# Kernel tuning notes

Hardware: AMD Instinct MI355X
Metric: run time of the kernel (lower is better)

Reference implementation:

```python
"""Hybrid decoder trunk (Hymba-style parallel head groups) with two causal token mixers.

Each layer is a single mixer sub-layer with DeepNorm post-normalisation and adaLN conditioning:
    shift, scale, gate = split(SiLU(c) @ W_ada + b_ada)
    h   = x * (1 + scale) + shift                           # modulated (already normalised) stream
    P   = h @ W_in  -> [uA | vA | zA | q | k | vB | zB]     # single combined input projection
    yA  = chunked gMLP spatial gating unit (8 groups, 128-position causal chunks)
    yB  = stick-breaking attention (8 heads, strictly causal, 128-query blocks)
    y   = concat(SiLU(zA) * yA, SiLU(zB) * yB) @ W_out       # single output projection
    x   = LayerNorm(alpha * x + gate * y),  alpha = (2*DEPTH)^(1/4)
Inputs: x (BATCH, SEQ, D_MODEL) f32, c (BATCH, D_MODEL) f32, per-layer weights stacked on a DEPTH axis.
Output: (BATCH, SEQ, D_MODEL).
"""
import math
import jax, jax.numpy as jnp
from jax import lax
import numpy as np

D_MODEL = 1024
BATCH = 8
SEQ = 2048
DEPTH = 1

D_MIX = D_MODEL
D_A = D_MIX // 2
D_B = D_MIX - D_A
N_GROUPS_A = 8
GROUP_DIM_A = D_A // N_GROUPS_A
HEAD_DIM = 64
N_HEADS_B = D_B // HEAD_DIM
CHUNK = 128
Q_BLOCK = 128
D_IN_PROJ = 3 * D_A + 4 * D_B
LN_EPS = 1e-5
DEEPNORM_ALPHA = (2.0 * DEPTH) ** 0.25
DEEPNORM_BETA = (8.0 * DEPTH) ** -0.25


def layer_norm(x, g, b):
    xf = x.astype(jnp.float32)
    mu = jnp.mean(xf, axis=-1, keepdims=True)
    var = jnp.mean(jnp.square(xf - mu), axis=-1, keepdims=True)
    y = (xf - mu) * lax.rsqrt(var + LN_EPS) * g.astype(jnp.float32) + b.astype(jnp.float32)
    return y.astype(x.dtype)


def chunked_sgu(u, v, ln_g, ln_b, w_s, b_s):
    """gMLP spatial gating within causal chunks of CHUNK positions.
    u, v: (B, S, D_A) after GELU; w_s: (G, CHUNK, CHUNK); b_s: (G, CHUNK)."""
    bsz, seq, _ = u.shape
    n_chunks = seq // CHUNK
    v = layer_norm(v, ln_g, ln_b)
    v = v.reshape(bsz, n_chunks, CHUNK, N_GROUPS_A, GROUP_DIM_A)
    causal = jnp.tril(jnp.ones((CHUNK, CHUNK), dtype=bool))
    w = jnp.where(causal[None], w_s, 0.0).astype(v.dtype)
    mixed = jnp.einsum('gts,bnsgc->bntgc', w, v) + b_s.T[None, None, :, :, None]
    return u * mixed.reshape(bsz, seq, D_A)


def stick_breaking_attention(q, k, v):
    """Strictly causal stick-breaking attention.
    q, k, v: (B, H, S, Dh). A[t,s] = sigmoid(z_ts) * prod_{s<j<t} (1 - sigmoid(z_tj))."""
    bsz, n_heads, seq, dh = q.shape
    n_blocks = seq // Q_BLOCK
    scale = 1.0 / math.sqrt(dh)
    q_blocks = q.reshape(bsz, n_heads, n_blocks, Q_BLOCK, dh).transpose(2, 0, 1, 3, 4)
    s_pos = jnp.arange(seq)

    def one_block(args):
        qb, blk = args
        z = jnp.einsum('bhtd,bhsd->bhts', qb, k).astype(jnp.float32) * scale
        t_pos = blk * Q_BLOCK + jnp.arange(Q_BLOCK)
        causal = s_pos[None, :] < t_pos[:, None]
        log_beta = jax.nn.log_sigmoid(z)
        log_1m_beta = jnp.where(causal, -jax.nn.softplus(z), 0.0)
        log_stick = lax.cumsum(log_1m_beta, axis=3, reverse=True) - log_1m_beta
        a = jnp.where(causal, jnp.exp(log_beta + log_stick), 0.0).astype(v.dtype)
        return jnp.einsum('bhts,bhsd->bhtd', a, v)

    out = lax.map(one_block, (q_blocks, jnp.arange(n_blocks)))
    return out.transpose(1, 0, 3, 2, 4).reshape(bsz, seq, n_heads * dh)


def setup_inputs(seed: int = 0) -> dict:
    key = jax.random.key(seed)
    ks = jax.random.split(key, 12)
    f32 = jnp.float32
    x = jax.random.normal(ks[0], (BATCH, SEQ, D_MODEL), f32)
    c = jax.random.normal(ks[1], (BATCH, D_MODEL), f32)
    w_ada = jax.random.normal(ks[2], (DEPTH, D_MODEL, 3 * D_MODEL), f32) * (0.5 * D_MODEL ** -0.5)
    b_ada = jax.random.normal(ks[3], (DEPTH, 3 * D_MODEL), f32) * 0.02
    w_in = jax.random.normal(ks[4], (DEPTH, D_MODEL, D_IN_PROJ), f32) * D_MODEL ** -0.5
    sgu_ln_g = 1.0 + 0.05 * jax.random.normal(ks[5], (DEPTH, D_A), f32)
    sgu_ln_b = 0.02 * jax.random.normal(ks[6], (DEPTH, D_A), f32)
    w_spatial = jax.random.normal(ks[7], (DEPTH, N_GROUPS_A, CHUNK, CHUNK), f32) * CHUNK ** -0.5
    b_spatial = 1.0 + 0.1 * jax.random.normal(ks[8], (DEPTH, N_GROUPS_A, CHUNK), f32)
    w_out = jax.random.normal(ks[9], (DEPTH, D_MIX, D_MODEL), f32) * (DEEPNORM_BETA * D_MIX ** -0.5)
    ln_g = 1.0 + 0.05 * jax.random.normal(ks[10], (DEPTH, D_MODEL), f32)
    ln_b = 0.02 * jax.random.normal(ks[11], (DEPTH, D_MODEL), f32)
    return {"x": x, "c": c, "w_ada": w_ada, "b_ada": b_ada, "w_in": w_in,
            "sgu_ln_g": sgu_ln_g, "sgu_ln_b": sgu_ln_b, "w_spatial": w_spatial,
            "b_spatial": b_spatial, "w_out": w_out, "ln_g": ln_g, "ln_b": ln_b}


def reference(x, c, w_ada, b_ada, w_in, sgu_ln_g, sgu_ln_b, w_spatial, b_spatial, w_out, ln_g, ln_b):
    bsz, seq, _ = x.shape
    split_points = np.cumsum([D_A, D_A, D_A, D_B, D_B, D_B])
    silu_c = jax.nn.silu(c)
    for layer in range(DEPTH):
        mod = silu_c @ w_ada[layer] + b_ada[layer]
        shift, scale, gate = jnp.split(mod, 3, axis=-1)
        h = x * (1.0 + scale[:, None, :]) + shift[:, None, :]

        proj = h @ w_in[layer]
        u_a, v_a, z_a, q, k, v_b, z_b = jnp.split(proj, split_points, axis=-1)

        y_a = chunked_sgu(jax.nn.gelu(u_a), jax.nn.gelu(v_a), sgu_ln_g[layer], sgu_ln_b[layer],
                          w_spatial[layer], b_spatial[layer])

        def heads(t):
            return t.reshape(bsz, seq, N_HEADS_B, HEAD_DIM).transpose(0, 2, 1, 3)
        y_b = stick_breaking_attention(heads(q), heads(k), heads(v_b))

        y = jnp.concatenate([jax.nn.silu(z_a) * y_a, jax.nn.silu(z_b) * y_b], axis=-1)
        y = y @ w_out[layer]

        x = layer_norm(DEEPNORM_ALPHA * x + gate[:, None, :] * y, ln_g[layer], ln_b[layer])
    return x
```

## Files before the change

kernel.hip:

```cpp
#include <hip/hip_runtime.h>
#include <hip/hip_cooperative_groups.h>
#include <cstdint>
#include <cstdio>
namespace cg = cooperative_groups;

#ifndef MODE
#define MODE 0
#endif

typedef unsigned short bf16_t;
typedef short bf16x8 __attribute__((ext_vector_type(8)));
typedef _Float16 f16x8 __attribute__((ext_vector_type(8)));
typedef float f32x4 __attribute__((ext_vector_type(4)));
typedef float f32x16 __attribute__((ext_vector_type(16)));
typedef unsigned u32x2 __attribute__((ext_vector_type(2)));
typedef unsigned u32x4 __attribute__((ext_vector_type(4)));

constexpr int D_MODEL = 1024, BATCH = 8, SEQ = 2048, NTOK = BATCH * SEQ;
constexpr int NPROJ = 3584, CHUNK = 128, NGRP = 8, NHEAD = 8;
constexpr int C_U = 0, C_V = 512, C_ZA = 1024, C_Q = 1536, C_K = 2048, C_VB = 2560, C_ZB = 3072;
constexpr float LN_EPS = 1e-5f;
constexpr float ALPHA = 1.189207115002721f;
constexpr float LOG2E = 1.4426950408889634f;
constexpr float QSCALE = 0.125f * LOG2E;
constexpr int NT = 512;
constexpr int LDS_BYTES = 131072 + 16;

__device__ __forceinline__ bf16_t f2bf(float f) { unsigned u = __float_as_uint(f); u += 0x7fffu + ((u >> 16) & 1u); return (bf16_t)(u >> 16); }
__device__ __forceinline__ float bf2f(bf16_t b) { return __uint_as_float(((unsigned)b) << 16); }
__device__ __forceinline__ float bflo(unsigned w) { return __uint_as_float(w << 16); }
__device__ __forceinline__ float bfhi(unsigned w) { return __uint_as_float(w & 0xffff0000u); }
typedef float f32x2_ __attribute__((ext_vector_type(2)));
typedef __bf16 bf16x2_ __attribute__((ext_vector_type(2)));
typedef _Float16 f16x2_ __attribute__((ext_vector_type(2)));
__device__ __forceinline__ unsigned cvt_pk_bf16(float lo, float hi) { f32x2_ v = {lo, hi}; return __builtin_bit_cast(unsigned, __builtin_convertvector(v, bf16x2_)); }
__device__ __forceinline__ unsigned cvt_pk_f16(float lo, float hi) { f32x2_ v = {lo, hi}; return __builtin_bit_cast(unsigned, __builtin_convertvector(v, f16x2_)); }
__device__ __forceinline__ float sigmoidf_(float v) { return __builtin_amdgcn_rcpf(1.0f + __builtin_amdgcn_exp2f(-v * LOG2E)); }
__device__ __forceinline__ float siluf_(float v) { return v * sigmoidf_(v); }
__device__ __forceinline__ float geluf_(float v) { return v * sigmoidf_(1.5957691216057308f * (v + 0.044715f * v * v * v)); }

constexpr size_t OFF_MOD = 0;
constexpr size_t OFF_HB = 1 << 20;
constexpr size_t OFF_WIN = OFF_HB + (size_t)NTOK * D_MODEL * 2;
constexpr size_t OFF_WOUT = OFF_WIN + (size_t)NPROJ * D_MODEL * 2;
constexpr size_t OFF_WSP = OFF_WOUT + (size_t)D_MODEL * D_MODEL * 2;
constexpr size_t OFF_PROJ = OFF_WSP + (size_t)NGRP * CHUNK * CHUNK * 2;
constexpr size_t OFF_Y = OFF_PROJ + (size_t)NTOK * NPROJ * 2;

struct Params {
    const float* x; const float* c; const float* w_ada; const float* b_ada; const float* w_in; const float* sgu_g; const float* sgu_b;
    const float* w_sp; const float* b_sp; const float* w_out; const float* ln_g; const float* ln_b;
    float* out; unsigned char* ws; int phase; int pad;
};


#define XB_TMO      128
#define XB_XCNT(j)  (256  + 64 * (j))
#define XB_XSUB(j)  (1280 + 64 * (j))
#define XB_XGEN(j)  (2304 + 64 * (j))
#define XB_TOP      3328
#define XB_TOPGEN   3392
#define XCD_BAR_WORDS 3456
#define XB_SPIN_CAP (1u << 18)
#define LAS __attribute__((address_space(3)))
__device__ __forceinline__ unsigned xb_ld(unsigned* p)              { return __hip_atomic_load(p, __ATOMIC_RELAXED, __HIP_MEMORY_SCOPE_AGENT); }
__device__ __forceinline__ unsigned xb_add(unsigned* p, unsigned v) { return __hip_atomic_fetch_add(p, v, __ATOMIC_RELAXED, __HIP_MEMORY_SCOPE_AGENT); }
__device__ __forceinline__ unsigned xb_xcc_id() { return (unsigned)__builtin_amdgcn_s_getreg((3 << 11) | 20) & 0xFu; }
#define XB_SPIN(cond, bar) do { unsigned _sp = 0; while (cond) { __builtin_amdgcn_s_sleep(1); \
    if ((++_sp & 255u) == 0u) { if (xb_ld(&(bar)[XB_TMO])) break; if (_sp > XB_SPIN_CAP) { atomicAdd(&(bar)[XB_TMO], 1u); break; } } } } while (0)
struct XcdBarrier { unsigned* bar; unsigned x; volatile LAS unsigned* st; };
__device__ __forceinline__ XcdBarrier xcd_barrier_post(unsigned* bar, volatile LAS unsigned* st) {
    XcdBarrier b; b.bar = bar; b.x = xb_xcc_id(); b.st = st;
    if (threadIdx.x == 0) (void)xb_add(&bar[XB_XCNT(b.x)], 1u);
    return b;
}
__device__ __forceinline__ void xcd_barrier_complete(unsigned* bar, unsigned x, unsigned& nloc, unsigned& nx) {
    const unsigned G = gridDim.x * gridDim.y * gridDim.z;
    unsigned sum, cnt, mine, sp = 0u;
    for (;;) {
        sum = 0u; cnt = 0u; mine = 0u;
#pragma unroll
        for (unsigned j = 0; j < 16; ++j) { const unsigned c = xb_ld(&bar[XB_XCNT(j)]); sum += c; cnt += (c > 0u) ? 1u : 0u; mine = (j == x) ? c : mine; }
        if (sum == G) break;
        __builtin_amdgcn_s_sleep(1);
        if ((++sp & 255u) == 0u) { if (xb_ld(&bar[XB_TMO])) break; if (sp > XB_SPIN_CAP) { atomicAdd(&bar[XB_TMO], 1u); break; } }
    }
    nloc = mine > 0u ? mine : 1u; nx = cnt > 0u ? cnt : 1u;
}
__device__ __forceinline__ void xcd_barrier(const XcdBarrier& b) {
    asm volatile("s_waitcnt vmcnt(0)" ::: "memory");
    __syncthreads();
    if (threadIdx.x == 0) {
        unsigned* bar = b.bar;
        __builtin_amdgcn_s_waitcnt(0);
        unsigned nloc = b.st[0], nx = b.st[1];
        if (nloc == 0u) { xcd_barrier_complete(bar, b.x, nloc, nx); b.st[0] = nloc; b.st[1] = nx; }
        const unsigned old = xb_add(&bar[XB_XSUB(b.x)], 1u);
        const unsigned gen = old / nloc;
        if (old + 1u == (gen + 1u) * nloc) {
            __builtin_amdgcn_fence(__ATOMIC_RELEASE, "agent");
            asm volatile("s_waitcnt vmcnt(0)" ::: "memory");
            const unsigned og = xb_add(&bar[XB_TOP], 1u);
            const unsigned tg = og / nx;
            if (og + 1u == (tg + 1u) * nx) xb_add(&bar[XB_TOPGEN], 1u);
            else XB_SPIN(xb_ld(&bar[XB_TOPGEN]) == tg, bar);
            __builtin_amdgcn_fence(__ATOMIC_ACQUIRE, "agent");
            xb_add(&bar[XB_XGEN(b.x)], 1u);
            asm volatile("s_waitcnt vmcnt(0)" ::: "memory");
        } else {
            XB_SPIN(xb_ld(&bar[XB_XGEN(b.x)]) == gen, bar);
            __builtin_amdgcn_fence(__ATOMIC_ACQUIRE, "agent");
            asm volatile("s_waitcnt vmcnt(0)" ::: "memory");
        }
    }
    __syncthreads();
}
constexpr size_t OFF_BAR = 128 * 1024;

__device__ void p0_prologue(const Params& p, unsigned char* lds) {
    int tid = threadIdx.x; asm volatile("" : "+v"(tid)); const int lane = tid & 63, wave = tid >> 6;
    float* mod = (float*)(p.ws + OFF_MOD);
    float* sc = (float*)lds;
    float* red = (float*)(lds + 32768);
    for (int it = blockIdx.x; it < 96; it += gridDim.x) {
        for (int i = tid; i < 8 * 1024; i += NT) sc[i] = siluf_(p.c[i]);
        __syncthreads();
        const int q = tid & 7, r = tid >> 3; const int c0 = it * 32 + q * 4;
        float acc[8][4];
#pragma unroll
        for (int b = 0; b < 8; ++b) { acc[b][0] = 0.f; acc[b][1] = 0.f; acc[b][2] = 0.f; acc[b][3] = 0.f; }
        f32x4 wv[16];
#pragma unroll
        for (int i = 0; i < 16; ++i) wv[i] = __builtin_nontemporal_load((const f32x4*)(p.w_ada + (size_t)(r + 64 * i) * 3072 + c0));
#pragma unroll
        for (int i = 0; i < 16; ++i) { const int k = r + 64 * i; const f32x4 w = wv[i];
#pragma unroll
            for (int b = 0; b < 8; ++b) { const float s = sc[b * 1024 + k]; acc[b][0] += s * w[0]; acc[b][1] += s * w[1]; acc[b][2] += s * w[2]; acc[b][3] += s * w[3]; } }
#pragma unroll
        for (int b = 0; b < 8; ++b)
#pragma unroll
            for (int j = 0; j < 4; ++j) { float v = acc[b][j]; v += __shfl_xor(v, 8); v += __shfl_xor(v, 16); v += __shfl_xor(v, 32); acc[b][j] = v; }
        if (lane < 8) {
#pragma unroll
            for (int b = 0; b < 8; ++b)
#pragma unroll
                for (int j = 0; j < 4; ++j) red[(wave * 8 + q) * 32 + b * 4 + j] = acc[b][j];
        }
        __syncthreads();
        if (tid < 256) { const int b = tid >> 5, col = tid & 31, qq = col >> 2, j = col & 3; float s = 0.f;
#pragma unroll
            for (int w = 0; w < 8; ++w) s += red[(w * 8 + qq) * 32 + b * 4 + j];
            mod[b * 3072 + it * 32 + col] = s + p.b_ada[it * 32 + col]; }
        __syncthreads();
    }
    float* tb = (float*)(lds + 49152);
    {   const int n4 = tid & 15, kk = tid >> 4;
        f32x4 v0, v1; int tile = blockIdx.x;
        auto tile_src = [&](int tl, const float*& W, bf16_t*& Wt, int& N, int& k0, int& n0) {
            if (tl < 896) { W = p.w_in; Wt = (bf16_t*)(p.ws + OFF_WIN); N = NPROJ; k0 = (tl / 56) * 64; n0 = (tl % 56) * 64; }
            else { const int t2 = tl - 896; W = p.w_out; Wt = (bf16_t*)(p.ws + OFF_WOUT); N = D_MODEL; k0 = (t2 / 16) * 64; n0 = (t2 % 16) * 64; } };
        if (tile < 896 + 256) { const float* W; bf16_t* Wt; int N, k0, n0; tile_src(tile, W, Wt, N, k0, n0);
            v0 = __builtin_nontemporal_load((const f32x4*)(W + (size_t)(k0 + kk) * N + n0 + n4 * 4)); v1 = __builtin_nontemporal_load((const f32x4*)(W + (size_t)(k0 + kk + 32) * N + n0 + n4 * 4)); }
        for (; tile < 896 + 256; tile += gridDim.x) {
            const float* W; bf16_t* Wt; int N, k0, n0; tile_src(tile, W, Wt, N, k0, n0);
            tb[kk * 65 + n4 * 4 + 0] = v0[0]; tb[kk * 65 + n4 * 4 + 1] = v0[1]; tb[kk * 65 + n4 * 4 + 2] = v0[2]; tb[kk * 65 + n4 * 4 + 3] = v0[3];
            tb[(kk + 32) * 65 + n4 * 4 + 0] = v1[0]; tb[(kk + 32) * 65 + n4 * 4 + 1] = v1[1]; tb[(kk + 32) * 65 + n4 * 4 + 2] = v1[2]; tb[(kk + 32) * 65 + n4 * 4 + 3] = v1[3];
            __syncthreads();
            const int nt2 = tile + gridDim.x;
            if (nt2 < 896 + 256) { const float* W2; bf16_t* Wt2; int N2, k02, n02; tile_src(nt2, W2, Wt2, N2, k02, n02);
                v0 = __builtin_nontemporal_load((const f32x4*)(W2 + (size_t)(k02 + kk) * N2 + n02 + n4 * 4)); v1 = __builtin_nontemporal_load((const f32x4*)(W2 + (size_t)(k02 + kk + 32) * N2 + n02 + n4 * 4)); }
            { const int n = tid >> 3, ks = tid & 7; u32x4 o;
              o[0] = cvt_pk_bf16(tb[(ks * 8 + 0) * 65 + n], tb[(ks * 8 + 1) * 65 + n]); o[1] = cvt_pk_bf16(tb[(ks * 8 + 2) * 65 + n], tb[(ks * 8 + 3) * 65 + n]);
              o[2] = cvt_pk_bf16(tb[(ks * 8 + 4) * 65 + n], tb[(ks * 8 + 5) * 65 + n]); o[3] = cvt_pk_bf16(tb[(ks * 8 + 6) * 65 + n], tb[(ks * 8 + 7) * 65 + n]);
              *(u32x4*)(Wt + (size_t)(n0 + n) * D_MODEL + k0 + ks * 8) = o; }
            __syncthreads();
        }
    }
    bf16_t* wsp = (bf16_t*)(p.ws + OFF_WSP);
    for (int i = blockIdx.x * NT + tid; i < NGRP * CHUNK * CHUNK / 8; i += gridDim.x * NT) {
        const int frag = i >> 6, l = i & 63, g = frag >> 5, tt = (frag >> 3) & 3, ks = frag & 7;
        const int t = tt * 32 + (l & 31), s0 = ks * 16 + (l >> 5) * 8; const int e = (g * CHUNK + t) * CHUNK + s0;
        const f32x4 a = *(const f32x4*)(p.w_sp + e), b = *(const f32x4*)(p.w_sp + e + 4);
        float v[8] = {a[0], a[1], a[2], a[3], b[0], b[1], b[2], b[3]};
#pragma unroll
        for (int j = 0; j < 8; ++j) v[j] = (s0 + j <= t) ? v[j] : 0.f;
        u32x4 o; o[0] = cvt_pk_bf16(v[0], v[1]); o[1] = cvt_pk_bf16(v[2], v[3]); o[2] = cvt_pk_bf16(v[4], v[5]); o[3] = cvt_pk_bf16(v[6], v[7]);
        *(u32x4*)(wsp + (size_t)i * 8) = o;
    }
}

__device__ void p_hconv(const Params& p) {
    const float* mod = (const float*)(p.ws + OFF_MOD); bf16_t* hb = (bf16_t*)(p.ws + OFF_HB);
    int tid = threadIdx.x; asm volatile("" : "+v"(tid));
    const size_t stride = (size_t)gridDim.x * NT, total = (size_t)NTOK * D_MODEL / 8;
    for (size_t i0 = (size_t)blockIdx.x * NT + tid; i0 < total; i0 += 4 * stride) {
        f32x4 x0[4], x1[4];
#pragma unroll
        for (int u = 0; u < 4; ++u) { const size_t i = i0 + u * stride; if (i < total) { x0[u] = __builtin_nontemporal_load((const f32x4*)(p.x + i * 8)); x1[u] = __builtin_nontemporal_load((const f32x4*)(p.x + i * 8 + 4)); } }
#pragma unroll
        for (int u = 0; u < 4; ++u) { const size_t i = i0 + u * stride; if (i < total) {
            const size_t e = i * 8; const int col = (int)(e & 1023); const int b = (int)(e >> 21);
            const f32x4 sh0 = *(const f32x4*)(mod + b * 3072 + col), sh1 = *(const f32x4*)(mod + b * 3072 + col + 4);
            const f32x4 sc0 = *(const f32x4*)(mod + b * 3072 + 1024 + col), sc1 = *(const f32x4*)(mod + b * 3072 + 1024 + col + 4);
            const f32x4 h0 = x0[u] * (1.0f + sc0) + sh0, h1 = x1[u] * (1.0f + sc1) + sh1;
            u32x4 o; o[0] = cvt_pk_bf16(h0[0], h0[1]); o[1] = cvt_pk_bf16(h0[2], h0[3]); o[2] = cvt_pk_bf16(h1[0], h1[1]); o[3] = cvt_pk_bf16(h1[2], h1[3]);
            *(u32x4*)(hb + e) = o; } }
    }
}

constexpr int BM = 256, BK = 64, HALF = 128, NXCD = 8, WGM = 8, HT = HALF * BK;
__device__ __forceinline__ int lds_byte(int r, int c) { int st = (r >> 4) * 2 + (c >> 5), rr = r & 15, cc = c & 31, ob = rr * 64 + cc * 2; return st * 1024 + (ob ^ (((ob >> 9) & 1) << 5)); }
__device__ __forceinline__ void stage_rc(int b, int& R, int& C) { int st = b / 1024, sb = b % 1024, swz = sb ^ (((sb >> 9) & 1) << 5); R = (st >> 1) * 16 + swz / 64; C = (st & 1) * 32 + (swz % 64) / 2; }

struct TileOrder {
    int nM, nN, nwg, G, c;
    __device__ void init(int M, int N, int G_, int c_) { nM = M / BM; nN = N / BM; nwg = nM * nN; G = G_; c = c_; }
    __device__ bool next(int i, int& pm, int& pn) const { const long L = (long)i * G + c; if (L >= nwg) return false; map((int)L, pm, pn); return true; }
    __device__ void map(int L, int& pm, int& pn) const {
        int wgid = L; { const int q = nwg / NXCD, r = nwg % NXCD, xcd = wgid % NXCD, off = wgid / NXCD; wgid = (xcd < r ? xcd * (q + 1) : r * (q + 1) + (xcd - r) * q) + off; }
        const int nig = WGM * nN, gid = wgid / nig, fm = gid * WGM, gsz = (nM - fm) < WGM ? (nM - fm) : WGM;
        pm = fm + ((wgid % nig) % gsz); pn = (wgid % nig) / gsz;
    }
};

__device__ __forceinline__ void gemm_tile(const bf16_t* __restrict__ A, const bf16_t* __restrict__ Bt, const int K, const int brow, const int bcol, bf16_t* shm, f32x4 (&acc)[2][2][4][2], const bool half = false) {
#define SA(b, h) (shm + ((b) * 2 + (h)) * HT)
#define SB(b, h) (shm + (4 + (b) * 2 + (h)) * HT)
#define STAGE(P, BASE, br, kt) do { const char* _gb = (const char*)(BASE) + ((size_t)(br) * K + (size_t)(kt) * BK) * 2; \
    for (int _i = 0; _i < 2; ++_i) { int _b = gtx * 16 + _i * 8192; \
      __builtin_amdgcn_global_load_lds((const unsigned*)(_gb + soff[_i]), (__attribute__((address_space(3))) unsigned*)((char*)(P) + _b), 16, 0, 0); } } while (0)
#define LDA(dst, b, h) for (int m = 0; m < 4; ++m) for (int k = 0; k < 2; ++k) \
    dst[m][k] = *reinterpret_cast<const bf16x8*>((char*)SA(b, h) + lds_byte(wr * 64 + m * 16 + fr, k * 32 + fq * 8))
#define LDB(dst, b, h) for (int n = 0; n < 2; ++n) for (int k = 0; k < 2; ++k) \
    dst[n][k] = *reinterpret_cast<const bf16x8*>((char*)SB(b, h) + lds_byte(wc * 32 + n * 16 + fr, k * 32 + fq * 8))
#define MMA(ai, bj, At_, Bt_) do { __builtin_amdgcn_s_setprio(1); \
    for (int m = 0; m < 4; ++m) for (int n = 0; n < 2; ++n) for (int k = 0; k < 2; ++k) \
      acc[ai][bj][m][n] = __builtin_amdgcn_mfma_f32_16x16x32_bf16(Bt_[n][k], At_[m][k], acc[ai][bj][m][n], 0, 0, 0); \
    __builtin_amdgcn_s_setprio(0); } while (0)
#define WAIT_V(n) asm volatile("s_waitcnt vmcnt(" #n ")" ::: "memory")
#define WAIT_L(n) asm volatile("s_waitcnt lgkmcnt(" #n ")" ::: "memory")
#define BAR __builtin_amdgcn_s_barrier()
#define SCHED __builtin_amdgcn_sched_barrier(0)
    int gtx = threadIdx.x; asm volatile("" : "+v"(gtx));
    const int wid = gtx >> 6, lane = gtx & 63, wr = __builtin_amdgcn_readfirstlane(wid >> 2), wc = wid & 3, fr = lane & 15, fq = lane >> 4;
#pragma unroll
    for (int a = 0; a < 2; ++a)
#pragma unroll
        for (int b = 0; b < 2; ++b)
#pragma unroll
            for (int m = 0; m < 4; ++m)
#pragma unroll
                for (int n = 0; n < 2; ++n) acc[a][b][m][n] = (f32x4){0.f, 0.f, 0.f, 0.f};
    bf16x8 At[4][2], B0[2][2], B1[2][2];
    unsigned soff[2];
    for (int _i = 0; _i < 2; ++_i) { int _r, _c; stage_rc(gtx * 16 + _i * 8192, _r, _c); soff[_i] = (unsigned)(_r * K + _c) * 2u; }
    const int nt = K / BK;
    STAGE(SB(0, 0), Bt, bcol, 0); STAGE(SA(0, 0), A, brow, 0);
    STAGE(SB(0, 1), Bt, bcol + HALF, 0); STAGE(SA(0, 1), A, brow + HALF, 0);
    if (wr == 1) BAR;
    WAIT_V(4); BAR;
    STAGE(SB(1, 0), Bt, bcol, 1); STAGE(SA(1, 0), A, brow, 1); STAGE(SB(1, 1), Bt, bcol + HALF, 1);
    WAIT_V(6); BAR;
    for (int t = 0; t < nt - 2; t += 2) {
        LDB(B0, 0, 0); SCHED; LDA(At, 0, 0); STAGE(SA(1, 1), A, brow + HALF, t + 1);
        WAIT_L(8); BAR; WAIT_L(0); MMA(0, 0, At, B0); BAR; SCHED;
        LDB(B1, 0, 1); STAGE(SB(0, 0), Bt, bcol, t + 2);
        BAR; WAIT_L(0); MMA(0, 1, At, B1); BAR;
        if (!half) { LDA(At, 0, 1); } STAGE(SA(0, 0), A, brow, t + 2);
        BAR; WAIT_L(0); if (!half) { MMA(1, 0, At, B0); } BAR; SCHED;
        STAGE(SB(0, 1), Bt, bcol + HALF, t + 2);
        WAIT_V(6); BAR; if (!half) { MMA(1, 1, At, B1); } BAR;
        LDB(B0, 1, 0); SCHED; LDA(At, 1, 0); STAGE(SA(0, 1), A, brow + HALF, t + 2);
        WAIT_L(8); BAR; WAIT_L(0); MMA(0, 0, At, B0); BAR; SCHED;
        LDB(B1, 1, 1); STAGE(SB(1, 0), Bt, bcol, t + 3);
        BAR; WAIT_L(0); MMA(0, 1, At, B1); BAR;
        if (!half) { LDA(At, 1, 1); } STAGE(SA(1, 0), A, brow, t + 3);
        BAR; WAIT_L(0); if (!half) { MMA(1, 0, At, B0); } BAR; SCHED;
        STAGE(SB(1, 1), Bt, bcol + HALF, t + 3);
        WAIT_V(6); BAR; if (!half) { MMA(1, 1, At, B1); } BAR;
    }
    { LDB(B0, 0, 0); LDA(At, 0, 0); STAGE(SA(1, 1), A, brow + HALF, nt - 1);
      BAR; WAIT_L(0); MMA(0, 0, At, B0); BAR;
      LDB(B1, 0, 1); BAR; WAIT_L(0); MMA(0, 1, At, B1); BAR;
      if (!half) { LDA(At, 0, 1); } WAIT_V(4); BAR; WAIT_L(0); if (!half) { MMA(1, 0, At, B0); MMA(1, 1, At, B1); } BAR; }
    { LDB(B0, 1, 0); LDA(At, 1, 0); WAIT_V(2); BAR; WAIT_L(0); MMA(0, 0, At, B0); BAR;
      LDB(B1, 1, 1); WAIT_V(0); BAR; WAIT_L(0); MMA(0, 1, At, B1); BAR;
      if (!half) { LDA(At, 1, 1); } BAR; WAIT_L(0); if (!half) { MMA(1, 0, At, B0); MMA(1, 1, At, B1); } BAR; }
    if (wr == 0) BAR;
#undef SA
#undef SB
#undef STAGE
#undef LDA
#undef LDB
#undef MMA
}

__device__ void p_inproj(const Params& p, unsigned char* lds) {
    const bf16_t* hb = (const bf16_t*)(p.ws + OFF_HB); const bf16_t* winT = (const bf16_t*)(p.ws + OFF_WIN); bf16_t* proj = (bf16_t*)(p.ws + OFF_PROJ);
    TileOrder ord; ord.init(NTOK, NPROJ, gridDim.x, blockIdx.x);
    const int G = gridDim.x, rem = ord.nwg % G, nsplit = (rem > 0 && 2 * rem <= G) ? rem : 0, nfull = ord.nwg - nsplit, nunits = nfull + 2 * nsplit;
    for (int i = 0;; ++i) {
        const int u = i * G + (int)blockIdx.x; if (u >= nunits) break;
        int pm, pn; const bool half = (u >= nfull); const int hsel = half ? ((u - nfull) & 1) : 0;
        ord.map(half ? nfull + ((u - nfull) >> 1) : u, pm, pn);
        f32x4 acc[2][2][4][2];
        gemm_tile(hb, winT, D_MODEL, pm * BM + hsel * HALF, pn * BM, (bf16_t*)lds, acc, half);
        int tx = threadIdx.x; asm volatile("" : "+v"(tx));
        const int wid = tx >> 6, lane = tx & 63, wr = wid >> 2, wc = wid & 3, fr = lane & 15, fq = lane >> 4;
        const int seg = pn >> 1;
#pragma unroll
        for (int ai = 0; ai < 2; ++ai) {
            if (half && ai == 1) break;
#pragma unroll
            for (int m = 0; m < 4; ++m) {
                const int row = pm * BM + hsel * HALF + ai * HALF + wr * 64 + m * 16 + fr;
                bf16_t* rowp = proj + (size_t)row * NPROJ + pn * BM + wc * 32 + fq * 4;
#pragma unroll
                for (int bj = 0; bj < 2; ++bj)
#pragma unroll
                    for (int n = 0; n < 2; ++n) {
                        f32x4 v = acc[ai][bj][m][n];
                        if (seg <= 1) { v[0] = geluf_(v[0]); v[1] = geluf_(v[1]); v[2] = geluf_(v[2]); v[3] = geluf_(v[3]); }
                        else if (seg == 2 || seg == 6) { v[0] = siluf_(v[0]); v[1] = siluf_(v[1]); v[2] = siluf_(v[2]); v[3] = siluf_(v[3]); }
                        else if (seg == 3) { v = v * QSCALE; }
                        u32x2 o; o[0] = cvt_pk_bf16(v[0], v[1]); o[1] = cvt_pk_bf16(v[2], v[3]);
                        *(u32x2*)(rowp + bj * HALF + n * 16) = o;
                    }
            }
        }
        asm volatile("s_waitcnt vmcnt(0)" ::: "memory");
    }
}

constexpr size_t OFF_STATS = 256 * 1024;
__device__ void p_outproj(const Params& p, unsigned char* lds, const XcdBarrier& bar, const bool fused) {
    const bf16_t* yb = (const bf16_t*)(p.ws + OFF_Y); const bf16_t* woutT = (const bf16_t*)(p.ws + OFF_WOUT); const float* mod = (const float*)(p.ws + OFF_MOD);
    TileOrder ord; ord.init(NTOK, D_MODEL, gridDim.x, blockIdx.x);
    for (int i = 0;; ++i) {
        int pm, pn; if (!ord.next(i, pm, pn)) break;
        f32x4 acc[2][2][4][2];
        gemm_tile(yb, woutT, D_MODEL, pm * BM, pn * BM, (bf16_t*)lds, acc);
        int tx = threadIdx.x; asm volatile("" : "+v"(tx));
        const int wid = tx >> 6, lane = tx & 63, wr = wid >> 2, wc = wid & 3, fr = lane & 15, fq = lane >> 4;
        const int b = (pm * BM) / SEQ; const int col0 = pn * BM + wc * 32 + fq * 4;
        {   f32x4 gate[2][2];
#pragma unroll
            for (int bj = 0; bj < 2; ++bj)
#pragma unroll
                for (int n = 0; n < 2; ++n) gate[bj][n] = *(const f32x4*)(mod + b * 3072 + 2048 + col0 + bj * HALF + n * 16);
#pragma unroll
            for (int ai = 0; ai < 2; ++ai) {
                f32x4 xv[4][2][2];
#pragma unroll
                for (int m = 0; m < 4; ++m) { const size_t off = (size_t)(pm * BM + ai * HALF + wr * 64 + m * 16 + fr) * D_MODEL + col0;
#pragma unroll
                    for (int bj = 0; bj < 2; ++bj)
#pragma unroll
                        for (int n = 0; n < 2; ++n) xv[m][bj][n] = __builtin_nontemporal_load((const f32x4*)(p.x + off + bj * HALF + n * 16)); }
#pragma unroll
                for (int m = 0; m < 4; ++m)
#pragma unroll
                    for (int bj = 0; bj < 2; ++bj)
#pragma unroll
                        for (int n = 0; n < 2; ++n) acc[ai][bj][m][n] = xv[m][bj][n] * ALPHA + gate[bj][n] * acc[ai][bj][m][n];
            } }
        if (!fused) {
#pragma unroll
            for (int ai = 0; ai < 2; ++ai)
#pragma unroll
                for (int m = 0; m < 4; ++m) { const size_t off = (size_t)(pm * BM + ai * HALF + wr * 64 + m * 16 + fr) * D_MODEL + col0;
#pragma unroll
                    for (int bj = 0; bj < 2; ++bj)
#pragma unroll
                        for (int n = 0; n < 2; ++n) *(f32x4*)(p.out + off + bj * HALF + n * 16) = acc[ai][bj][m][n]; }
            asm volatile("s_waitcnt vmcnt(0)" ::: "memory");
            continue;
        }
        float* P = (float*)lds;
        float* S = (float*)(lds + 8192);
        float* gstats = (float*)(p.ws + OFF_STATS);
#pragma unroll
        for (int ai = 0; ai < 2; ++ai)
#pragma unroll
            for (int m = 0; m < 4; ++m) { float s1 = 0.f, s2 = 0.f;
#pragma unroll
                for (int bj = 0; bj < 2; ++bj)
#pragma unroll
                    for (int n = 0; n < 2; ++n) { const f32x4 v = acc[ai][bj][m][n]; s1 += (v[0] + v[1]) + (v[2] + v[3]); s2 += (v[0] * v[0] + v[1] * v[1]) + (v[2] * v[2] + v[3] * v[3]); }
                s1 += __shfl_xor(s1, 16); s2 += __shfl_xor(s2, 16); s1 += __shfl_xor(s1, 32); s2 += __shfl_xor(s2, 32);
                if (fq == 0) { const int rl = ai * HALF + wr * 64 + m * 16 + fr; P[(rl * 4 + wc) * 2] = s1; P[(rl * 4 + wc) * 2 + 1] = s2; } }
        __syncthreads();
        if (tx < 256) { const f32x4 a = *(const f32x4*)(P + tx * 8), c2 = *(const f32x4*)(P + tx * 8 + 4);
            float* gp = gstats + ((size_t)(pm * BM + tx) * 4 + pn) * 2; gp[0] = (a[0] + a[2]) + (c2[0] + c2[2]); gp[1] = (a[1] + a[3]) + (c2[1] + c2[3]); }
        xcd_barrier(bar);
        if (tx < 256) { const float* gp = gstats + (size_t)(pm * BM + tx) * 8; const f32x4 a = *(const f32x4*)gp, c2 = *(const f32x4*)(gp + 4);
            const float mean = ((a[0] + a[2]) + (c2[0] + c2[2])) * (1.0f / 1024.f); const float ex2 = ((a[1] + a[3]) + (c2[1] + c2[3])) * (1.0f / 1024.f);
            const float var = fmaxf(ex2 - mean * mean, 0.f); S[tx * 2] = mean; S[tx * 2 + 1] = 1.0f / sqrtf(var + LN_EPS); }
        __syncthreads();
        {   f32x4 gg[2][2], bb[2][2];
#pragma unroll
            for (int bj = 0; bj < 2; ++bj)
#pragma unroll
                for (int n = 0; n < 2; ++n) { gg[bj][n] = *(const f32x4*)(p.ln_g + col0 + bj * HALF + n * 16); bb[bj][n] = *(const f32x4*)(p.ln_b + col0 + bj * HALF + n * 16); }
#pragma unroll
            for (int ai = 0; ai < 2; ++ai)
#pragma unroll
                for (int m = 0; m < 4; ++m) { const int rl = ai * HALF + wr * 64 + m * 16 + fr; const float mean = S[rl * 2], rstd = S[rl * 2 + 1];
                    const size_t off = (size_t)(pm * BM + rl) * D_MODEL + col0;
#pragma unroll
                    for (int bj = 0; bj < 2; ++bj)
#pragma unroll
                        for (int n = 0; n < 2; ++n) __builtin_nontemporal_store((acc[ai][bj][m][n] - mean) * rstd * gg[bj][n] + bb[bj][n], (f32x4*)(p.out + off + bj * HALF + n * 16)); } }
    }
}

constexpr int KROW = 72;
__device__ __forceinline__ float relu_(float x) { int i = __builtin_bit_cast(int, x); i = i > 0 ? i : 0; return __builtin_bit_cast(float, i); }
__device__ __forceinline__ void softplus_pack(const f32x16& z, f16x8 (&lf)[2]) {
    unsigned w[8];
#pragma unroll
    for (int i = 0; i < 8; ++i) {
        const float z0 = z[2 * i], z1 = z[2 * i + 1];
        const float l0 = __builtin_amdgcn_logf(1.0f + __builtin_amdgcn_exp2f(-__builtin_fabsf(z0))), l1 = __builtin_amdgcn_logf(1.0f + __builtin_amdgcn_exp2f(-__builtin_fabsf(z1)));
        w[i] = cvt_pk_f16(relu_(z0) + l0, relu_(z1) + l1);
    }
    u32x4 t0 = {w[0], w[1], w[2], w[3]}, t1 = {w[4], w[5], w[6], w[7]};
    lf[0] = __builtin_bit_cast(f16x8, t0); lf[1] = __builtin_bit_cast(f16x8, t1);
}
__device__ __forceinline__ void expo_pack(const f32x16& z, const f32x16& cum, bf16x8 (&pf)[2]) {
    unsigned w[8];
#pragma unroll
    for (int i = 0; i < 8; ++i) w[i] = cvt_pk_bf16(__builtin_amdgcn_exp2f(z[2 * i] + cum[2 * i]), __builtin_amdgcn_exp2f(z[2 * i + 1] + cum[2 * i + 1]));
    u32x4 t0 = {w[0], w[1], w[2], w[3]}, t1 = {w[4], w[5], w[6], w[7]};
    pf[0] = __builtin_bit_cast(bf16x8, t0); pf[1] = __builtin_bit_cast(bf16x8, t1);
}
__device__ __forceinline__ void exp_pack(const f32x16& e, bf16x8 (&pf)[2]) {
    unsigned w[8];
#pragma unroll
    for (int i = 0; i < 8; ++i) w[i] = cvt_pk_bf16(__builtin_amdgcn_exp2f(e[2 * i]), __builtin_amdgcn_exp2f(e[2 * i + 1]));
    u32x4 t0 = {w[0], w[1], w[2], w[3]}, t1 = {w[4], w[5], w[6], w[7]};
    pf[0] = __builtin_bit_cast(bf16x8, t0); pf[1] = __builtin_bit_cast(bf16x8, t1);
}
__device__ __forceinline__ f32x16 bcast16(float v) { f32x16 r;
#pragma unroll
    for (int i = 0; i < 16; ++i) r[i] = v;
    return r; }

__device__ __forceinline__ void tile_transpose(float* reg, const f32x16& acc, const float add, const int c, const int hh, const int lane, f32x4 (&out)[4]) {
    asm volatile("" ::: "memory");
#pragma unroll
    for (int g4 = 0; g4 < 4; ++g4) { f32x4 v = {acc[4 * g4 + 0] + add, acc[4 * g4 + 1] + add, acc[4 * g4 + 2] + add, acc[4 * g4 + 3] + add}; *(f32x4*)(reg + c * 36 + 8 * g4 + 4 * hh) = v; }
    asm volatile("" ::: "memory");
    const int t = lane >> 1, half = lane & 1;
#pragma unroll
    for (int j = 0; j < 4; ++j) out[j] = *(const f32x4*)(reg + t * 36 + half * 16 + 4 * j);
    asm volatile("" ::: "memory");
}

constexpr int VTROW = 40;
__device__ __forceinline__ void attn_wave_item(const Params& p, unsigned char* lds, const int b, const int h, const int qblk) {
    const bf16_t* proj = (const bf16_t*)(p.ws + OFF_PROJ); bf16_t* yb = (bf16_t*)(p.ws + OFF_Y);
    int tid = threadIdx.x; asm volatile("" : "+v"(tid)); const int lane = tid & 63, wave = __builtin_amdgcn_readfirstlane(tid >> 6), c = lane & 31, hh = lane >> 5;
    bf16_t* Kw = (bf16_t*)(lds + wave * 9728);
    bf16_t* Vt = (bf16_t*)(lds + wave * 9728 + 4608);
    const size_t tokbase = (size_t)b * SEQ; const int tq0 = qblk * 32;
    bf16x8 qf[4];
    { const bf16_t* qp = proj + (tokbase + tq0 + c) * NPROJ + C_Q + h * 64 + hh * 8;
#pragma unroll
      for (int ks = 0; ks < 4; ++ks) qf[ks] = *(const bf16x8*)(qp + ks * 16); }
    f16x8 uf[2];
#pragma unroll
    for (int ks2 = 0; ks2 < 2; ++ks2)
#pragma unroll
        for (int jj = 0; jj < 8; ++jj) { const int key = 16 * ks2 + 8 * (jj >> 2) + 4 * hh + (jj & 3); uf[ks2][jj] = (key >= c) ? (_Float16)-1.0f : (_Float16)0.0f; }
    f32x16 o0 = bcast16(0.f), o1 = bcast16(0.f);
    float R = 0.f;
    const int swr = ((c >> 3) & 3) << 3;
    const int lkey = lane >> 3, lch = lane & 7;
    const bf16_t* kvbase = proj + (tokbase + lkey) * NPROJ + h * 64 + lch * 8;
    u32x4 kreg[4], vreg[4];
#pragma unroll
    for (int j = 0; j < 4; ++j) { const bf16_t* rp = kvbase + (size_t)(tq0 + 8 * j) * NPROJ; kreg[j] = *(const u32x4*)(rp + C_K); vreg[j] = *(const u32x4*)(rp + C_VB); }
#pragma unroll
    for (int ks = 0; ks < 4; ++ks) asm volatile("" : "+v"(qf[ks]));
    for (int ks0 = tq0; ks0 >= 0; ks0 -= 32) {
        asm volatile("" ::: "memory");
#pragma unroll
        for (int j = 0; j < 4; ++j) { const int key = lkey + 8 * j; const int spk = ((key & ~12) | ((key & 4) << 1) | ((key & 8) >> 1)) ^ ((lch & 3) << 3);
            *(u32x4*)(Kw + key * KROW + lch * 8) = kreg[j];
            bf16_t* vp = Vt + (lch * 8) * VTROW + spk;
#pragma unroll
            for (int e = 0; e < 4; ++e) { vp[(2 * e) * VTROW] = (bf16_t)(vreg[j][e] & 0xffffu); vp[(2 * e + 1) * VTROW] = (bf16_t)(vreg[j][e] >> 16); } }
        asm volatile("" ::: "memory");
        if (ks0 >= 32) {
#pragma unroll
            for (int j = 0; j < 4; ++j) { const bf16_t* rp = kvbase + (size_t)(ks0 - 32 + 8 * j) * NPROJ; kreg[j] = *(const u32x4*)(rp + C_K); vreg[j] = *(const u32x4*)(rp + C_VB); }
        }
        f32x16 z = bcast16(0.f);
#pragma unroll
        for (int ks = 0; ks < 4; ++ks) { const bf16x8 kf = *(const bf16x8*)(Kw + c * KROW + ks * 16 + hh * 8); z = __builtin_amdgcn_mfma_f32_32x32x16_bf16(kf, qf[ks], z, 0, 0, 0); }
        if (ks0 == tq0) {
#pragma unroll
            for (int r = 0; r < 16; ++r) { const int sl = (r & 3) + 8 * (r >> 2) + 4 * hh; z[r] = (sl >= c) ? -__builtin_inff() : z[r]; }
        }
        f16x8 lf[2]; softplus_pack(z, lf);
        f32x16 e = z + R;
        e = __builtin_amdgcn_mfma_f32_32x32x16_f16(uf[0], lf[0], e, 0, 0, 0);
        e = __builtin_amdgcn_mfma_f32_32x32x16_f16(uf[1], lf[1], e, 0, 0, 0);
        bf16x8 pf[2]; exp_pack(e, pf);
        { const float z0 = z[0]; const float cum0 = (z0 == -__builtin_inff()) ? R : (e[0] - z0); R = __shfl(cum0, c); }
#pragma unroll
        for (int ks2 = 0; ks2 < 2; ++ks2) {
            const bf16x8 v0 = *(const bf16x8*)(Vt + (c) * VTROW + ((ks2 * 16 + hh * 8) ^ swr)), v1 = *(const bf16x8*)(Vt + (32 + c) * VTROW + ((ks2 * 16 + hh * 8) ^ swr));
            o0 = __builtin_amdgcn_mfma_f32_32x32x16_bf16(v0, pf[ks2], o0, 0, 0, 0); o1 = __builtin_amdgcn_mfma_f32_32x32x16_bf16(v1, pf[ks2], o1, 0, 0, 0);
        }
        if (__builtin_amdgcn_ballot_w64(R > -140.0f) == 0ull) break;
    }
    { float* reg = (float*)(lds + 77824 + wave * 4608);
      const int t = lane >> 1, half = lane & 1; const size_t tok = tokbase + tq0 + t;
      const bf16_t* zp = proj + tok * NPROJ + C_ZB + h * 64 + half * 16; bf16_t* yp = yb + tok * D_MODEL + 512 + h * 64 + half * 16;
      u32x4 zz[2][2];
#pragma unroll
      for (int dt = 0; dt < 2; ++dt) { zz[dt][0] = *(const u32x4*)(zp + dt * 32); zz[dt][1] = *(const u32x4*)(zp + dt * 32 + 8); }
#pragma unroll
      for (int dt = 0; dt < 2; ++dt) { f32x4 ov[4]; tile_transpose(reg, dt ? o1 : o0, 0.f, c, hh, lane, ov);
#pragma unroll
          for (int q = 0; q < 2; ++q) { const u32x4 z4 = zz[dt][q]; const f32x4 a = ov[2 * q], b2 = ov[2 * q + 1]; u32x4 o;
              o[0] = cvt_pk_bf16(bflo(z4[0]) * a[0], bfhi(z4[0]) * a[1]); o[1] = cvt_pk_bf16(bflo(z4[1]) * a[2], bfhi(z4[1]) * a[3]);
              o[2] = cvt_pk_bf16(bflo(z4[2]) * b2[0], bfhi(z4[2]) * b2[1]); o[3] = cvt_pk_bf16(bflo(z4[3]) * b2[2], bfhi(z4[3]) * b2[3]);
              *(u32x4*)(yp + dt * 32 + 8 * q) = o; } } }
}

constexpr int VROW = 136;
__device__ __forceinline__ void sgu_item(const Params& p, unsigned char* lds, const int ch, const int hf) {
    const bf16_t* proj = (const bf16_t*)(p.ws + OFF_PROJ); bf16_t* yb = (bf16_t*)(p.ws + OFF_Y); const bf16_t* wsp = (const bf16_t*)(p.ws + OFF_WSP);
    int tid = threadIdx.x; asm volatile("" : "+v"(tid)); const int lane = tid & 63, wave = __builtin_amdgcn_readfirstlane(tid >> 6), c = lane & 31, hh = lane >> 5;
    float* stats = (float*)(lds + 73728);
    bf16_t* vw = (bf16_t*)(lds + wave * 8704);
    const size_t tok0 = (size_t)ch * CHUNK;
    const int g = hf * 4 + (wave >> 1), ct = wave & 1, ch0 = g * 64 + ct * 32;
    u32x4 vv[2][4];
#pragma unroll
    for (int i = 0; i < 2; ++i) { const bf16_t* vp = proj + (tok0 + lane + 64 * i) * NPROJ + C_V + ch0;
#pragma unroll
        for (int j = 0; j < 4; ++j) vv[i][j] = *(const u32x4*)(vp + 8 * j); }
    bf16x8 wf[20];
#pragma unroll
    for (int tt = 0; tt < 4; ++tt) {
#pragma unroll
        for (int ks = 0; ks < 2 * (tt + 1); ++ks) wf[tt * (tt + 1) + ks] = *(const bf16x8*)(wsp + ((size_t)(((g * 4 + tt) * 8 + ks) * 64 + lane)) * 8); }
    { const int l16 = lane & 15, tq = lane >> 4;
#pragma unroll
      for (int it4 = 0; it4 < 4; ++it4) { const int token = wave * 16 + it4 * 4 + tq; const bf16_t* vp = proj + (tok0 + token) * NPROJ + C_V + l16 * 8; float s1 = 0.f, s2 = 0.f;
          u32x4 w[4];
#pragma unroll
          for (int i = 0; i < 4; ++i) w[i] = *(const u32x4*)(vp + i * 128);
#pragma unroll
          for (int i = 0; i < 4; ++i)
#pragma unroll
              for (int e = 0; e < 4; ++e) { const float a = bflo(w[i][e]), bb = bfhi(w[i][e]); s1 += a + bb; s2 += a * a + bb * bb; }
#pragma unroll
          for (int o = 1; o < 16; o <<= 1) { s1 += __shfl_xor(s1, o); s2 += __shfl_xor(s2, o); }
          const float mean = s1 * (1.0f / 512.f); const float var = fmaxf(s2 * (1.0f / 512.f) - mean * mean, 0.f);
          if (l16 == 0) { stats[token * 2] = mean; stats[token * 2 + 1] = 1.0f / sqrtf(var + LN_EPS); } } }
    __syncthreads();
#pragma unroll
    for (int i = 0; i < 2; ++i) { const int sidx = lane + 64 * i; const float mean = stats[sidx * 2], rstd = stats[sidx * 2 + 1];
#pragma unroll
        for (int j = 0; j < 4; ++j)
#pragma unroll
            for (int e = 0; e < 4; ++e) { const int cl = 8 * j + 2 * e; const unsigned w = vv[i][j][e];
                const float a = (bflo(w) - mean) * rstd * p.sgu_g[ch0 + cl] + p.sgu_b[ch0 + cl], bb = (bfhi(w) - mean) * rstd * p.sgu_g[ch0 + cl + 1] + p.sgu_b[ch0 + cl + 1];
                vw[cl * VROW + sidx] = f2bf(a); vw[(cl + 1) * VROW + sidx] = f2bf(bb); } }
    asm volatile("" ::: "memory");
    const bf16_t* vrow = vw + c * VROW + hh * 8;
    float* reg = (float*)(lds + 74752 + wave * 4608);
#pragma unroll
    for (int tt = 0; tt < 4; ++tt) {
        const float bs = p.b_sp[g * CHUNK + tt * 32 + c];
        const int t2 = lane >> 1, half = lane & 1; const size_t tok = tok0 + tt * 32 + t2;
        const bf16_t* up = proj + tok * NPROJ + C_U + ch0 + half * 16; const bf16_t* zp = proj + tok * NPROJ + C_ZA + ch0 + half * 16; bf16_t* yp = yb + tok * D_MODEL + ch0 + half * 16;
        const u32x4 u0 = *(const u32x4*)(up), u1 = *(const u32x4*)(up + 8), z0 = *(const u32x4*)(zp), z1 = *(const u32x4*)(zp + 8);
        f32x16 acc = bcast16(0.f);
#pragma unroll
        for (int ks = 0; ks < 2 * (tt + 1); ++ks) { const bf16x8 af = *(const bf16x8*)(vrow + ks * 16); acc = __builtin_amdgcn_mfma_f32_32x32x16_bf16(af, wf[tt * (tt + 1) + ks], acc, 0, 0, 0); }
        f32x4 mv[4]; tile_transpose(reg, acc, bs, c, hh, lane, mv);
#pragma unroll
        for (int q = 0; q < 2; ++q) { const u32x4 uu = q ? u1 : u0, zz = q ? z1 : z0; const f32x4 a = mv[2 * q], b2 = mv[2 * q + 1]; u32x4 o;
            o[0] = cvt_pk_bf16(bflo(zz[0]) * bflo(uu[0]) * a[0], bfhi(zz[0]) * bfhi(uu[0]) * a[1]); o[1] = cvt_pk_bf16(bflo(zz[1]) * bflo(uu[1]) * a[2], bfhi(zz[1]) * bfhi(uu[1]) * a[3]);
            o[2] = cvt_pk_bf16(bflo(zz[2]) * bflo(uu[2]) * b2[0], bfhi(zz[2]) * bfhi(uu[2]) * b2[1]); o[3] = cvt_pk_bf16(bflo(zz[3]) * bflo(uu[3]) * b2[2], bfhi(zz[3]) * bfhi(uu[3]) * b2[3]);
            *(u32x4*)(yp + 8 * q) = o; }
    }
    __syncthreads();
}

__device__ void p_mixers(const Params& p, unsigned char* lds) {
    const int wave = __builtin_amdgcn_readfirstlane((int)threadIdx.x >> 6);
    for (int it = blockIdx.x; it < 256; it += gridDim.x) {
        const int xcd = it & 7, slot = it >> 3; const int bh = xcd * 8 + (slot >> 2), pr = slot & 3;
        for (int u = 0; u < 2; ++u) attn_wave_item(p, lds, bh >> 3, bh & 7, (u ? pr : 7 - pr) * 8 + wave);
    }
    __syncthreads();
    for (int it = blockIdx.x; it < 256; it += gridDim.x) sgu_item(p, lds, it >> 1, it & 1);
}

__device__ void p_ln(const Params& p) {
    int tid = threadIdx.x; asm volatile("" : "+v"(tid)); const int lane = tid & 63, wave = tid >> 6;
    for (int row = blockIdx.x * 8 + wave; row < NTOK; row += gridDim.x * 8) {
        float* rp = p.out + (size_t)row * D_MODEL; f32x4 v[4]; float s = 0.f;
#pragma unroll
        for (int j = 0; j < 4; ++j) { v[j] = *(const f32x4*)(rp + lane * 4 + 256 * j); s += (v[j][0] + v[j][1]) + (v[j][2] + v[j][3]); }
#pragma unroll
        for (int o = 32; o; o >>= 1) s += __shfl_xor(s, o);
        const float mu = s * (1.0f / 1024.f); float q = 0.f;
#pragma unroll
        for (int j = 0; j < 4; ++j) { const f32x4 d = v[j] - mu; q += (d[0] * d[0] + d[1] * d[1]) + (d[2] * d[2] + d[3] * d[3]); }
#pragma unroll
        for (int o = 32; o; o >>= 1) q += __shfl_xor(q, o);
        const float rstd = 1.0f / sqrtf(q * (1.0f / 1024.f) + LN_EPS);
#pragma unroll
        for (int j = 0; j < 4; ++j) { const int col = lane * 4 + 256 * j; const f32x4 g = *(const f32x4*)(p.ln_g + col), bb = *(const f32x4*)(p.ln_b + col);
            *(f32x4*)(rp + col) = (v[j] - mu) * rstd * g + bb; }
    }
}

#if MODE == 0
__global__ void __launch_bounds__(NT, 2) mega(Params p) {
    extern __shared__ __attribute__((aligned(16))) unsigned char lds[];
    volatile LAS unsigned* st = (volatile LAS unsigned*)((LAS unsigned char*)lds + 131072);
    if (threadIdx.x == 0) { st[0] = 0u; st[1] = 0u; st[2] = 0u; st[3] = 0u; }
    __syncthreads();
    const XcdBarrier bar = xcd_barrier_post((unsigned*)(p.ws + OFF_BAR), st);
    if (p.pad == 0x7fffffff) cg::this_grid().sync();
    p0_prologue(p, lds); xcd_barrier(bar);
    p_hconv(p); xcd_barrier(bar);
    p_inproj(p, lds); xcd_barrier(bar);
    p_mixers(p, lds); xcd_barrier(bar);
    const bool fused = (gridDim.x == 256);
    p_outproj(p, lds, bar, fused);
    if (!fused) { xcd_barrier(bar); p_ln(p); }
}
#else
__global__ void __launch_bounds__(NT, 2) mega(Params p) { extern __shared__ __attribute__((aligned(16))) unsigned char lds[]; p0_prologue(p, lds); }
__global__ void __launch_bounds__(NT, 2) k_ph1(Params p) { p_hconv(p); }
__global__ void __launch_bounds__(NT, 2) k_ph2(Params p) { extern __shared__ __attribute__((aligned(16))) unsigned char lds[]; p_inproj(p, lds); }
__global__ void __launch_bounds__(NT, 2) k_ph3(Params p) { extern __shared__ __attribute__((aligned(16))) unsigned char lds[]; p_mixers(p, lds); }
__global__ void __launch_bounds__(NT, 2) k_ph4(Params p) { extern __shared__ __attribute__((aligned(16))) unsigned char lds[]; XcdBarrier bar{}; p_outproj(p, lds, bar, false); }
__global__ void __launch_bounds__(NT, 2) k_ph5(Params p) { p_ln(p); }
#endif

extern "C" void kernel_launch(void* const* d_in, const int* in_sizes, int n_in, void* d_out, int out_size, void* d_ws, size_t ws_size, hipStream_t stream) {
    static int grid_blocks = 0;
    if (!grid_blocks) {
        int dev = 0, cus = 0, per_cu = 0;
        (void)hipGetDevice(&dev);
        (void)hipDeviceGetAttribute(&cus, hipDeviceAttributeMultiprocessorCount, dev);
        if (hipFuncSetAttribute((const void*)mega, hipFuncAttributeMaxDynamicSharedMemorySize, LDS_BYTES) != hipSuccess) fprintf(stderr, "hipFuncSetAttribute failed\n");
        if (hipOccupancyMaxActiveBlocksPerMultiprocessor(&per_cu, (const void*)mega, NT, LDS_BYTES) != hipSuccess || per_cu < 1) { fprintf(stderr, "occupancy query: %d\n", per_cu); per_cu = 1; }
        (void)hipGetLastError();
        if (per_cu > 1) per_cu = 1;
        grid_blocks = cus * per_cu;
    }
    Params p{};
    p.x = (const float*)d_in[0]; p.c = (const float*)d_in[1]; p.w_ada = (const float*)d_in[2]; p.b_ada = (const float*)d_in[3]; p.w_in = (const float*)d_in[4];
    p.sgu_g = (const float*)d_in[5]; p.sgu_b = (const float*)d_in[6]; p.w_sp = (const float*)d_in[7]; p.b_sp = (const float*)d_in[8]; p.w_out = (const float*)d_in[9];
    p.ln_g = (const float*)d_in[10]; p.ln_b = (const float*)d_in[11]; p.out = (float*)d_out; p.ws = (unsigned char*)d_ws; p.phase = 0; p.pad = 0;
#if MODE == 0
    (void)hipMemsetAsync((char*)d_ws + OFF_BAR, 0, XCD_BAR_WORDS * 4, stream);
    void* args[] = {&p};
    hipError_t e = hipLaunchCooperativeKernel((const void*)mega, dim3(grid_blocks), dim3(NT), args, LDS_BYTES, stream);
    if (e != hipSuccess) fprintf(stderr, "cooperative launch failed: %s (grid %d)\n", hipGetErrorString(e), grid_blocks);
#else
    hipFuncSetAttribute((const void*)k_ph2, hipFuncAttributeMaxDynamicSharedMemorySize, LDS_BYTES);
    hipFuncSetAttribute((const void*)k_ph3, hipFuncAttributeMaxDynamicSharedMemorySize, LDS_BYTES);
    hipFuncSetAttribute((const void*)k_ph4, hipFuncAttributeMaxDynamicSharedMemorySize, LDS_BYTES);
    hipLaunchKernelGGL(mega, dim3(grid_blocks), dim3(NT), LDS_BYTES, stream, p);
    hipLaunchKernelGGL(k_ph1, dim3(grid_blocks), dim3(NT), 0, stream, p);
    hipLaunchKernelGGL(k_ph2, dim3(grid_blocks), dim3(NT), LDS_BYTES, stream, p);
    hipLaunchKernelGGL(k_ph3, dim3(grid_blocks), dim3(NT), LDS_BYTES, stream, p);
    hipLaunchKernelGGL(k_ph4, dim3(grid_blocks), dim3(NT), LDS_BYTES, stream, p);
    hipLaunchKernelGGL(k_ph5, dim3(grid_blocks), dim3(NT), 0, stream, p);
#endif
}
```

Baseline: 321.4 us.

## Persistent pipelined GEMM, fused LN stats, interleaved mixers, self-resetting barrier

Several independent changes. The GEMM tile routine becomes a persistent scheduler that prefetches the next tile's operands during the current tile's last k-steps. SGU LayerNorm statistics are now read from a precomputed workspace buffer instead of being recomputed per chunk. Attention and SGU work are interleaved per wave, dropping block-wide syncs, and V is transposed with ds_read_tr instructions. Weight transposition is double-buffered with a rebalanced tile assignment, and the barrier state moves to a device global that resets itself at kernel exit, replacing the per-launch memset. This adds complexity and relies on the exit reset for correctness across launches.

```diff
diff --git a/kernel.hip b/kernel.hip
--- a/kernel.hip
+++ b/kernel.hip
@@ -38,6 +38,11 @@
 __device__ __forceinline__ float sigmoidf_(float v) { return __builtin_amdgcn_rcpf(1.0f + __builtin_amdgcn_exp2f(-v * LOG2E)); }
 __device__ __forceinline__ float siluf_(float v) { return v * sigmoidf_(v); }
 __device__ __forceinline__ float geluf_(float v) { return v * sigmoidf_(1.5957691216057308f * (v + 0.044715f * v * v * v)); }
+typedef float f32x2v __attribute__((ext_vector_type(2)));
+__device__ __forceinline__ f32x2v gelu2_(f32x2v v) { const f32x2v u = v * ((v * v) * 0.044715f + 1.0f); const f32x2v t = u * (-1.5957691216057308f * LOG2E);
+    f32x2v e; e.x = __builtin_amdgcn_exp2f(t.x); e.y = __builtin_amdgcn_exp2f(t.y); const f32x2v d = e + 1.0f; f32x2v r; r.x = __builtin_amdgcn_rcpf(d.x); r.y = __builtin_amdgcn_rcpf(d.y); return v * r; }
+__device__ __forceinline__ f32x2v silu2_(f32x2v v) { const f32x2v t = v * (-LOG2E);
+    f32x2v e; e.x = __builtin_amdgcn_exp2f(t.x); e.y = __builtin_amdgcn_exp2f(t.y); const f32x2v d = e + 1.0f; f32x2v r; r.x = __builtin_amdgcn_rcpf(d.x); r.y = __builtin_amdgcn_rcpf(d.y); return v * r; }
 
 constexpr size_t OFF_MOD = 0;
 constexpr size_t OFF_HB = 1 << 20;
@@ -46,6 +51,7 @@
 constexpr size_t OFF_WSP = OFF_WOUT + (size_t)D_MODEL * D_MODEL * 2;
 constexpr size_t OFF_PROJ = OFF_WSP + (size_t)NGRP * CHUNK * CHUNK * 2;
 constexpr size_t OFF_Y = OFF_PROJ + (size_t)NTOK * NPROJ * 2;
+constexpr size_t OFF_VST = OFF_Y + (size_t)NTOK * D_MODEL * 2;
 
 struct Params {
     const float* x; const float* c; const float* w_ada; const float* b_ada; const float* w_in; const float* sgu_g; const float* sgu_b;
@@ -115,7 +121,21 @@
     }
     __syncthreads();
 }
-constexpr size_t OFF_BAR = 128 * 1024;
+#define XB_EXIT 64
+__device__ unsigned g_bar[XCD_BAR_WORDS];
+__device__ __forceinline__ void xcd_barrier_retire(unsigned* bar) {
+    __syncthreads();
+    if (threadIdx.x == 0) {
+        const unsigned G = gridDim.x * gridDim.y * gridDim.z;
+        if (xb_add(&bar[XB_EXIT], 1u) == G - 1u) {
+            __hip_atomic_store(&bar[XB_TMO], 0u, __ATOMIC_RELAXED, __HIP_MEMORY_SCOPE_AGENT);
+            for (int j = 0; j < 16; ++j) { __hip_atomic_store(&bar[XB_XCNT(j)], 0u, __ATOMIC_RELAXED, __HIP_MEMORY_SCOPE_AGENT); __hip_atomic_store(&bar[XB_XSUB(j)], 0u, __ATOMIC_RELAXED, __HIP_MEMORY_SCOPE_AGENT);
+                                           __hip_atomic_store(&bar[XB_XGEN(j)], 0u, __ATOMIC_RELAXED, __HIP_MEMORY_SCOPE_AGENT); }
+            __hip_atomic_store(&bar[XB_TOP], 0u, __ATOMIC_RELAXED, __HIP_MEMORY_SCOPE_AGENT); __hip_atomic_store(&bar[XB_TOPGEN], 0u, __ATOMIC_RELAXED, __HIP_MEMORY_SCOPE_AGENT);
+            __hip_atomic_store(&bar[XB_EXIT], 0u, __ATOMIC_RELAXED, __HIP_MEMORY_SCOPE_AGENT);
+        }
+    }
+}
 
 __device__ void p0_prologue(const Params& p, unsigned char* lds) {
     int tid = threadIdx.x; asm volatile("" : "+v"(tid)); const int lane = tid & 63, wave = tid >> 6;
@@ -155,26 +175,34 @@
     }
     float* tb = (float*)(lds + 49152);
     {   const int n4 = tid & 15, kk = tid >> 4;
-        f32x4 v0, v1; int tile = blockIdx.x;
+        f32x4 v0, v1;
+        const int G = gridDim.x, bx = blockIdx.x, nh = (G > 96) ? G - 96 : 0, r1 = (nh > 0 && 5 * nh <= 896 + 256) ? 5 : 0, T1 = r1 * nh;
+        auto my_tile = [&](int k) -> int { if (bx >= 96) { if (k < r1) return (bx - 96) + k * nh; k -= r1; } return T1 + bx + k * G; };
         auto tile_src = [&](int tl, const float*& W, bf16_t*& Wt, int& N, int& k0, int& n0) {
             if (tl < 896) { W = p.w_in; Wt = (bf16_t*)(p.ws + OFF_WIN); N = NPROJ; k0 = (tl / 56) * 64; n0 = (tl % 56) * 64; }
             else { const int t2 = tl - 896; W = p.w_out; Wt = (bf16_t*)(p.ws + OFF_WOUT); N = D_MODEL; k0 = (t2 / 16) * 64; n0 = (t2 % 16) * 64; } };
-        if (tile < 896 + 256) { const float* W; bf16_t* Wt; int N, k0, n0; tile_src(tile, W, Wt, N, k0, n0);
-            v0 = __builtin_nontemporal_load((const f32x4*)(W + (size_t)(k0 + kk) * N + n0 + n4 * 4)); v1 = __builtin_nontemporal_load((const f32x4*)(W + (size_t)(k0 + kk + 32) * N + n0 + n4 * 4)); }
-        for (; tile < 896 + 256; tile += gridDim.x) {
-            const float* W; bf16_t* Wt; int N, k0, n0; tile_src(tile, W, Wt, N, k0, n0);
-            tb[kk * 65 + n4 * 4 + 0] = v0[0]; tb[kk * 65 + n4 * 4 + 1] = v0[1]; tb[kk * 65 + n4 * 4 + 2] = v0[2]; tb[kk * 65 + n4 * 4 + 3] = v0[3];
-            tb[(kk + 32) * 65 + n4 * 4 + 0] = v1[0]; tb[(kk + 32) * 65 + n4 * 4 + 1] = v1[1]; tb[(kk + 32) * 65 + n4 * 4 + 2] = v1[2]; tb[(kk + 32) * 65 + n4 * 4 + 3] = v1[3];
-            __syncthreads();
-            const int nt2 = tile + gridDim.x;
-            if (nt2 < 896 + 256) { const float* W2; bf16_t* Wt2; int N2, k02, n02; tile_src(nt2, W2, Wt2, N2, k02, n02);
-                v0 = __builtin_nontemporal_load((const f32x4*)(W2 + (size_t)(k02 + kk) * N2 + n02 + n4 * 4)); v1 = __builtin_nontemporal_load((const f32x4*)(W2 + (size_t)(k02 + kk + 32) * N2 + n02 + n4 * 4)); }
-            { const int n = tid >> 3, ks = tid & 7; u32x4 o;
-              o[0] = cvt_pk_bf16(tb[(ks * 8 + 0) * 65 + n], tb[(ks * 8 + 1) * 65 + n]); o[1] = cvt_pk_bf16(tb[(ks * 8 + 2) * 65 + n], tb[(ks * 8 + 3) * 65 + n]);
-              o[2] = cvt_pk_bf16(tb[(ks * 8 + 4) * 65 + n], tb[(ks * 8 + 5) * 65 + n]); o[3] = cvt_pk_bf16(tb[(ks * 8 + 6) * 65 + n], tb[(ks * 8 + 7) * 65 + n]);
-              *(u32x4*)(Wt + (size_t)(n0 + n) * D_MODEL + k0 + ks * 8) = o; }
-            __syncthreads();
-        }
+        f32x4 w0, w1;
+#define TP_LOAD(R0, R1, TL) do { if ((TL) < 896 + 256) { const float* W_; bf16_t* Wt_; int N_, k0_, n0_; tile_src((TL), W_, Wt_, N_, k0_, n0_); \
+            R0 = __builtin_nontemporal_load((const f32x4*)(W_ + (size_t)(k0_ + kk) * N_ + n0_ + n4 * 4)); R1 = __builtin_nontemporal_load((const f32x4*)(W_ + (size_t)(k0_ + kk + 32) * N_ + n0_ + n4 * 4)); } } while (0)
+#define TP_BODY(R0, R1, TL, TLNEXT) do { const float* W; bf16_t* Wt; int N, k0, n0; tile_src((TL), W, Wt, N, k0, n0); \
+            tb[kk * 65 + n4 * 4 + 0] = R0[0]; tb[kk * 65 + n4 * 4 + 1] = R0[1]; tb[kk * 65 + n4 * 4 + 2] = R0[2]; tb[kk * 65 + n4 * 4 + 3] = R0[3]; \
+            tb[(kk + 32) * 65 + n4 * 4 + 0] = R1[0]; tb[(kk + 32) * 65 + n4 * 4 + 1] = R1[1]; tb[(kk + 32) * 65 + n4 * 4 + 2] = R1[2]; tb[(kk + 32) * 65 + n4 * 4 + 3] = R1[3]; \
+            __syncthreads(); \
+            TP_LOAD(R0, R1, (TLNEXT)); \
+            { const int n = tid >> 3, ks = tid & 7; u32x4 o; \
+              o[0] = cvt_pk_bf16(tb[(ks * 8 + 0) * 65 + n], tb[(ks * 8 + 1) * 65 + n]); o[1] = cvt_pk_bf16(tb[(ks * 8 + 2) * 65 + n], tb[(ks * 8 + 3) * 65 + n]); \
+              o[2] = cvt_pk_bf16(tb[(ks * 8 + 4) * 65 + n], tb[(ks * 8 + 5) * 65 + n]); o[3] = cvt_pk_bf16(tb[(ks * 8 + 6) * 65 + n], tb[(ks * 8 + 7) * 65 + n]); \
+              *(u32x4*)(Wt + (size_t)(n0 + n) * D_MODEL + k0 + ks * 8) = o; } \
+            __syncthreads(); } while (0)
+        TP_LOAD(v0, v1, my_tile(0)); TP_LOAD(w0, w1, my_tile(1));
+        for (int kidx = 0;; kidx += 2) {
+            const int ta = my_tile(kidx); if (ta >= 896 + 256) break;
+            TP_BODY(v0, v1, ta, my_tile(kidx + 2));
+            const int tb2 = my_tile(kidx + 1); if (tb2 >= 896 + 256) break;
+            TP_BODY(w0, w1, tb2, my_tile(kidx + 3));
+        }
+#undef TP_LOAD
+#undef TP_BODY
     }
     bf16_t* wsp = (bf16_t*)(p.ws + OFF_WSP);
     for (int i = blockIdx.x * NT + tid; i < NGRP * CHUNK * CHUNK / 8; i += gridDim.x * NT) {
@@ -223,26 +251,40 @@
     }
 };
 
-__device__ __forceinline__ void gemm_tile(const bf16_t* __restrict__ A, const bf16_t* __restrict__ Bt, const int K, const int brow, const int bcol, bf16_t* shm, f32x4 (&acc)[2][2][4][2], const bool half = false) {
-#define SA(b, h) (shm + ((b) * 2 + (h)) * HT)
-#define SB(b, h) (shm + (4 + (b) * 2 + (h)) * HT)
-#define STAGE(P, BASE, br, kt) do { const char* _gb = (const char*)(BASE) + ((size_t)(br) * K + (size_t)(kt) * BK) * 2; \
-    for (int _i = 0; _i < 2; ++_i) { int _b = gtx * 16 + _i * 8192; \
-      __builtin_amdgcn_global_load_lds((const unsigned*)(_gb + soff[_i]), (__attribute__((address_space(3))) unsigned*)((char*)(P) + _b), 16, 0, 0); } } while (0)
-#define LDA(dst, b, h) for (int m = 0; m < 4; ++m) for (int k = 0; k < 2; ++k) \
-    dst[m][k] = *reinterpret_cast<const bf16x8*>((char*)SA(b, h) + lds_byte(wr * 64 + m * 16 + fr, k * 32 + fq * 8))
-#define LDB(dst, b, h) for (int n = 0; n < 2; ++n) for (int k = 0; k < 2; ++k) \
-    dst[n][k] = *reinterpret_cast<const bf16x8*>((char*)SB(b, h) + lds_byte(wc * 32 + n * 16 + fr, k * 32 + fq * 8))
-#define MMA(ai, bj, At_, Bt_) do { __builtin_amdgcn_s_setprio(1); \
-    for (int m = 0; m < 4; ++m) for (int n = 0; n < 2; ++n) for (int k = 0; k < 2; ++k) \
-      acc[ai][bj][m][n] = __builtin_amdgcn_mfma_f32_16x16x32_bf16(Bt_[n][k], At_[m][k], acc[ai][bj][m][n], 0, 0, 0); \
-    __builtin_amdgcn_s_setprio(0); } while (0)
-#define WAIT_V(n) asm volatile("s_waitcnt vmcnt(" #n ")" ::: "memory")
-#define WAIT_L(n) asm volatile("s_waitcnt lgkmcnt(" #n ")" ::: "memory")
-#define BAR __builtin_amdgcn_s_barrier()
-#define SCHED __builtin_amdgcn_sched_barrier(0)
+struct GUnit { int pm, pn, half, hsel; };
+constexpr int HTB = HALF * BK * 2;
+template <class Epi, class Sched>
+__device__ __forceinline__ void gemm_phase(LAS unsigned char* lds, const bf16_t* __restrict__ Ag, const bf16_t* __restrict__ Btg, const Sched& S, const Epi& E) {
+    constexpr int K = D_MODEL, nt = K / BK;
     int gtx = threadIdx.x; asm volatile("" : "+v"(gtx));
-    const int wid = gtx >> 6, lane = gtx & 63, wr = __builtin_amdgcn_readfirstlane(wid >> 2), wc = wid & 3, fr = lane & 15, fq = lane >> 4;
+    const int wid = __builtin_amdgcn_readfirstlane(gtx >> 6), lane = gtx & 63, wr = wid >> 2, wc = wid & 3, fr = lane & 15, fq = lane >> 4;
+    unsigned voff[2], voffB[2];
+#pragma unroll
+    for (int i = 0; i < 2; ++i) { int R, C; stage_rc(gtx * 16 + i * 8192, R, C); voff[i] = (unsigned)(R * K + C) * 2u;
+        const int rho = R & 31, nn = rho >> 4, ii = rho & 15, p32 = 8 * (ii >> 2) + 4 * nn + (ii & 3);
+        const int Rg = Epi::PERM ? ((R >> 5) * 64 + p32) : R;
+        voffB[i] = (unsigned)(Rg * K + C) * 2u; }
+    constexpr size_t bstep = Epi::PERM ? (size_t)32 * K * 2 : (size_t)HALF * K * 2;
+    constexpr size_t kstep = (size_t)(BK * 2), hstep = (size_t)HALF * K * 2, tstep = 2 * hstep;
+    const unsigned ldsw = (unsigned)wid * 1024u;
+    const int aoff = lds_byte(wr * 64 + fr, fq * 8), boff = lds_byte(wc * 32 + fr, fq * 8);
+#define PG8_SA(b, h) (((b) * 2 + (h)) * HTB)
+#define PG8_SB(b, h) ((4 + (b) * 2 + (h)) * HTB)
+#define PG8_STAGE_(bufoff, gbase, vo) do { _Pragma("unroll") for (int _i = 0; _i < 2; ++_i) \
+        __builtin_amdgcn_global_load_lds((const unsigned*)((const char*)(gbase) + (vo)[_i]), (LAS unsigned*)(lds + (bufoff) + ldsw + _i * 8192), 16, 0, 0); } while (0)
+#define PG8_STAGE(bufoff, gbase) PG8_STAGE_(bufoff, gbase, voff)
+#define PG8_STAGEB(bufoff, gbase, h) PG8_STAGE_(bufoff, (gbase) + (h) * bstep, voffB)
+#define PG8_LDA(dst, b, h) do { _Pragma("unroll") for (int m = 0; m < 4; ++m) _Pragma("unroll") for (int k = 0; k < 2; ++k) dst[m][k] = *(const LAS bf16x8*)(lds + PG8_SA(b, h) + aoff + m * 2048 + k * 1024); } while (0)
+#define PG8_LDB(dst, b, h) do { _Pragma("unroll") for (int n = 0; n < 2; ++n) _Pragma("unroll") for (int k = 0; k < 2; ++k) dst[n][k] = *(const LAS bf16x8*)(lds + PG8_SB(b, h) + boff + n * 2048 + k * 1024); } while (0)
+#define PG8_MMA(ai, bj, At, Bt) do { __builtin_amdgcn_s_setprio(1); _Pragma("unroll") for (int m = 0; m < 4; ++m) _Pragma("unroll") for (int n = 0; n < 2; ++n) _Pragma("unroll") for (int k = 0; k < 2; ++k) \
+        acc[ai][bj][m][n] = __builtin_amdgcn_mfma_f32_16x16x32_bf16(Bt[n][k], At[m][k], acc[ai][bj][m][n], 0, 0, 0); __builtin_amdgcn_s_setprio(0); } while (0)
+#define PG8_WAIT_V(n) asm volatile("s_waitcnt vmcnt(" #n ")" ::: "memory")
+#define PG8_WAIT_L(n) asm volatile("s_waitcnt lgkmcnt(" #n ")" ::: "memory")
+#define PG8_BAR __builtin_amdgcn_s_barrier()
+#define PG8_SCHED __builtin_amdgcn_sched_barrier(0)
+    GUnit cur, nxt; int ui = 0;
+    if (!S.next(0, cur)) return;
+    f32x4 acc[2][2][4][2];
 #pragma unroll
     for (int a = 0; a < 2; ++a)
 #pragma unroll
@@ -252,61 +294,76 @@
 #pragma unroll
                 for (int n = 0; n < 2; ++n) acc[a][b][m][n] = (f32x4){0.f, 0.f, 0.f, 0.f};
     bf16x8 At[4][2], B0[2][2], B1[2][2];
-    unsigned soff[2];
-    for (int _i = 0; _i < 2; ++_i) { int _r, _c; stage_rc(gtx * 16 + _i * 8192, _r, _c); soff[_i] = (unsigned)(_r * K + _c) * 2u; }
-    const int nt = K / BK;
-    STAGE(SB(0, 0), Bt, bcol, 0); STAGE(SA(0, 0), A, brow, 0);
-    STAGE(SB(0, 1), Bt, bcol + HALF, 0); STAGE(SA(0, 1), A, brow + HALF, 0);
-    if (wr == 1) BAR;
-    WAIT_V(4); BAR;
-    STAGE(SB(1, 0), Bt, bcol, 1); STAGE(SA(1, 0), A, brow, 1); STAGE(SB(1, 1), Bt, bcol + HALF, 1);
-    WAIT_V(6); BAR;
-    for (int t = 0; t < nt - 2; t += 2) {
-        LDB(B0, 0, 0); SCHED; LDA(At, 0, 0); STAGE(SA(1, 1), A, brow + HALF, t + 1);
-        WAIT_L(8); BAR; WAIT_L(0); MMA(0, 0, At, B0); BAR; SCHED;
-        LDB(B1, 0, 1); STAGE(SB(0, 0), Bt, bcol, t + 2);
-        BAR; WAIT_L(0); MMA(0, 1, At, B1); BAR;
-        if (!half) { LDA(At, 0, 1); } STAGE(SA(0, 0), A, brow, t + 2);
-        BAR; WAIT_L(0); if (!half) { MMA(1, 0, At, B0); } BAR; SCHED;
-        STAGE(SB(0, 1), Bt, bcol + HALF, t + 2);
-        WAIT_V(6); BAR; if (!half) { MMA(1, 1, At, B1); } BAR;
-        LDB(B0, 1, 0); SCHED; LDA(At, 1, 0); STAGE(SA(0, 1), A, brow + HALF, t + 2);
-        WAIT_L(8); BAR; WAIT_L(0); MMA(0, 0, At, B0); BAR; SCHED;
-        LDB(B1, 1, 1); STAGE(SB(1, 0), Bt, bcol, t + 3);
-        BAR; WAIT_L(0); MMA(0, 1, At, B1); BAR;
-        if (!half) { LDA(At, 1, 1); } STAGE(SA(1, 0), A, brow, t + 3);
-        BAR; WAIT_L(0); if (!half) { MMA(1, 0, At, B0); } BAR; SCHED;
-        STAGE(SB(1, 1), Bt, bcol + HALF, t + 3);
-        WAIT_V(6); BAR; if (!half) { MMA(1, 1, At, B1); } BAR;
-    }
-    { LDB(B0, 0, 0); LDA(At, 0, 0); STAGE(SA(1, 1), A, brow + HALF, nt - 1);
-      BAR; WAIT_L(0); MMA(0, 0, At, B0); BAR;
-      LDB(B1, 0, 1); BAR; WAIT_L(0); MMA(0, 1, At, B1); BAR;
-      if (!half) { LDA(At, 0, 1); } WAIT_V(4); BAR; WAIT_L(0); if (!half) { MMA(1, 0, At, B0); MMA(1, 1, At, B1); } BAR; }
-    { LDB(B0, 1, 0); LDA(At, 1, 0); WAIT_V(2); BAR; WAIT_L(0); MMA(0, 0, At, B0); BAR;
-      LDB(B1, 1, 1); WAIT_V(0); BAR; WAIT_L(0); MMA(0, 1, At, B1); BAR;
-      if (!half) { LDA(At, 1, 1); } BAR; WAIT_L(0); if (!half) { MMA(1, 0, At, B0); MMA(1, 1, At, B1); } BAR; }
-    if (wr == 0) BAR;
-#undef SA
-#undef SB
-#undef STAGE
-#undef LDA
-#undef LDB
-#undef MMA
-}
-
-__device__ void p_inproj(const Params& p, unsigned char* lds) {
-    const bf16_t* hb = (const bf16_t*)(p.ws + OFF_HB); const bf16_t* winT = (const bf16_t*)(p.ws + OFF_WIN); bf16_t* proj = (bf16_t*)(p.ws + OFF_PROJ);
-    TileOrder ord; ord.init(NTOK, NPROJ, gridDim.x, blockIdx.x);
-    const int G = gridDim.x, rem = ord.nwg % G, nsplit = (rem > 0 && 2 * rem <= G) ? rem : 0, nfull = ord.nwg - nsplit, nunits = nfull + 2 * nsplit;
-    for (int i = 0;; ++i) {
-        const int u = i * G + (int)blockIdx.x; if (u >= nunits) break;
-        int pm, pn; const bool half = (u >= nfull); const int hsel = half ? ((u - nfull) & 1) : 0;
-        ord.map(half ? nfull + ((u - nfull) >> 1) : u, pm, pn);
-        f32x4 acc[2][2][4][2];
-        gemm_tile(hb, winT, D_MODEL, pm * BM + hsel * HALF, pn * BM, (bf16_t*)lds, acc, half);
+    const char* cA = (const char*)Ag + (size_t)cur.pm * tstep + (size_t)cur.hsel * hstep; const char* cB = (const char*)Btg + (size_t)cur.pn * tstep;
+    PG8_STAGEB(PG8_SB(0, 0), cB, 0); PG8_STAGEB(PG8_SB(0, 1), cB, 1); PG8_STAGE(PG8_SA(0, 0), cA); PG8_STAGE(PG8_SA(0, 1), cA + hstep);
+    if (wr == 1) PG8_BAR;
+    PG8_WAIT_V(2); PG8_BAR;
+    PG8_STAGEB(PG8_SB(1, 0), cB + kstep, 0); PG8_STAGE(PG8_SA(1, 0), cA + kstep); PG8_STAGEB(PG8_SB(1, 1), cB + kstep, 1);
+    PG8_WAIT_V(6); PG8_BAR;
+    for (;;) {
+        const bool has_next = S.next(ui + 1, nxt);
+        const char* nA = has_next ? (const char*)Ag + (size_t)nxt.pm * tstep + (size_t)nxt.hsel * hstep : cA; const char* nB = has_next ? (const char*)Btg + (size_t)nxt.pn * tstep : cB;
+        const bool full = !cur.half;
+        for (int t = 0; t < nt; t += 2) {
+            const bool last = (t == nt - 2);
+            const char* a1 = cA + (size_t)(t + 1) * kstep;
+            const char* a2 = last ? nA : cA + (size_t)(t + 2) * kstep; const char* b2 = last ? nB : cB + (size_t)(t + 2) * kstep;
+            const char* a3 = a2 + kstep; const char* b3 = b2 + kstep;
+            PG8_LDB(B0, 0, 0); PG8_LDB(B1, 0, 1); PG8_SCHED; PG8_LDA(At, 0, 0); PG8_STAGE(PG8_SA(1, 1), a1 + hstep);
+            PG8_WAIT_V(8); PG8_WAIT_L(0); PG8_BAR; PG8_MMA(0, 0, At, B0); PG8_MMA(0, 1, At, B1); PG8_BAR; PG8_SCHED;
+            if (full) { PG8_LDA(At, 0, 1); } PG8_STAGEB(PG8_SB(0, 0), b2, 0); PG8_STAGEB(PG8_SB(0, 1), b2, 1); PG8_STAGE(PG8_SA(0, 0), a2);
+            PG8_WAIT_V(8); PG8_WAIT_L(0); PG8_BAR; if (full) { PG8_MMA(1, 0, At, B0); PG8_MMA(1, 1, At, B1); } PG8_BAR; PG8_SCHED;
+            PG8_LDB(B0, 1, 0); PG8_LDB(B1, 1, 1); PG8_SCHED; PG8_LDA(At, 1, 0); PG8_STAGE(PG8_SA(0, 1), a2 + hstep);
+            PG8_WAIT_V(8); PG8_WAIT_L(0); PG8_BAR; PG8_MMA(0, 0, At, B0); PG8_MMA(0, 1, At, B1); PG8_BAR; PG8_SCHED;
+            if (full) { PG8_LDA(At, 1, 1); } PG8_STAGEB(PG8_SB(1, 0), b3, 0); PG8_STAGEB(PG8_SB(1, 1), b3, 1); PG8_STAGE(PG8_SA(1, 0), a3);
+            PG8_WAIT_V(8); PG8_WAIT_L(0); PG8_BAR; if (full) { PG8_MMA(1, 0, At, B0); PG8_MMA(1, 1, At, B1); } PG8_BAR; PG8_SCHED;
+        }
+        if (wr == 0) PG8_BAR;
+        E(acc, cur);
+        if (!has_next) break;
+#pragma unroll
+        for (int a = 0; a < 2; ++a)
+#pragma unroll
+            for (int b = 0; b < 2; ++b)
+#pragma unroll
+                for (int m = 0; m < 4; ++m)
+#pragma unroll
+                    for (int n = 0; n < 2; ++n) acc[a][b][m][n] = (f32x4){0.f, 0.f, 0.f, 0.f};
+        cur = nxt; cA = nA; cB = nB; ++ui;
+        if (wr == 1) PG8_BAR;
+    }
+    PG8_WAIT_V(0);
+    PG8_BAR;
+#undef PG8_SA
+#undef PG8_SB
+#undef PG8_STAGE
+#undef PG8_STAGEB
+#undef PG8_STAGE_
+#undef PG8_LDA
+#undef PG8_LDB
+#undef PG8_MMA
+#undef PG8_WAIT_V
+#undef PG8_WAIT_L
+#undef PG8_BAR
+#undef PG8_SCHED
+}
+
+struct InprojSched {
+    TileOrder ord; int G, c, nfull, nunits;
+    __device__ void init(int G_, int c_) { ord.init(NTOK, NPROJ, G_, c_); G = G_; c = c_; const int rem = ord.nwg % G, nsplit = (rem > 0 && 2 * rem <= G) ? rem : 0; nfull = ord.nwg - nsplit; nunits = nfull + 2 * nsplit; }
+    __device__ bool next(int i, GUnit& u) const {
+        const int L = i * G + c; if (L >= nunits) return false;
+        u.half = (L >= nfull) ? 1 : 0; u.hsel = u.half ? ((L - nfull) & 1) : 0;
+        ord.map(u.half ? nfull + ((L - nfull) >> 1) : L, u.pm, u.pn); return true;
+    }
+};
+struct EpiInproj {
+    static constexpr bool PERM = true;
+    bf16_t* proj; float* vstb;
+    __device__ __forceinline__ void operator()(const f32x4 (&acc)[2][2][4][2], const GUnit& u) const {
         int tx = threadIdx.x; asm volatile("" : "+v"(tx));
         const int wid = tx >> 6, lane = tx & 63, wr = wid >> 2, wc = wid & 3, fr = lane & 15, fq = lane >> 4;
+        const int pm = u.pm, pn = u.pn, hsel = u.hsel; const bool half = u.half != 0;
         const int seg = pn >> 1;
 #pragma unroll
         for (int ai = 0; ai < 2; ++ai) {
@@ -314,32 +371,48 @@
 #pragma unroll
             for (int m = 0; m < 4; ++m) {
                 const int row = pm * BM + hsel * HALF + ai * HALF + wr * 64 + m * 16 + fr;
-                bf16_t* rowp = proj + (size_t)row * NPROJ + pn * BM + wc * 32 + fq * 4;
-#pragma unroll
-                for (int bj = 0; bj < 2; ++bj)
+                bf16_t* rowp = proj + (size_t)row * NPROJ + pn * BM + wc * 64 + fq * 8;
+                float s1 = 0.f, s2 = 0.f;
+#pragma unroll
+                for (int bj = 0; bj < 2; ++bj) {
+                    u32x4 o4;
 #pragma unroll
                     for (int n = 0; n < 2; ++n) {
                         f32x4 v = acc[ai][bj][m][n];
-                        if (seg <= 1) { v[0] = geluf_(v[0]); v[1] = geluf_(v[1]); v[2] = geluf_(v[2]); v[3] = geluf_(v[3]); }
-                        else if (seg == 2 || seg == 6) { v[0] = siluf_(v[0]); v[1] = siluf_(v[1]); v[2] = siluf_(v[2]); v[3] = siluf_(v[3]); }
+                        if (seg <= 1) { const f32x2v a = gelu2_((f32x2v){v[0], v[1]}), b2 = gelu2_((f32x2v){v[2], v[3]}); v = (f32x4){a.x, a.y, b2.x, b2.y}; }
+                        else if (seg == 2 || seg == 6) { const f32x2v a = silu2_((f32x2v){v[0], v[1]}), b2 = silu2_((f32x2v){v[2], v[3]}); v = (f32x4){a.x, a.y, b2.x, b2.y}; }
                         else if (seg == 3) { v = v * QSCALE; }
-                        u32x2 o; o[0] = cvt_pk_bf16(v[0], v[1]); o[1] = cvt_pk_bf16(v[2], v[3]);
-                        *(u32x2*)(rowp + bj * HALF + n * 16) = o;
+                        const unsigned o0 = cvt_pk_bf16(v[0], v[1]), o1 = cvt_pk_bf16(v[2], v[3]);
+                        o4[2 * n] = o0; o4[2 * n + 1] = o1;
+                        if (seg == 1) {
+                            const float a0 = bflo(o0), a1 = bfhi(o0), a2 = bflo(o1), a3 = bfhi(o1);
+                            s1 += (a0 + a1) + (a2 + a3); s2 += (a0 * a0 + a1 * a1) + (a2 * a2 + a3 * a3); }
                     }
+                    *(u32x4*)(rowp + bj * 32) = o4;
+                }
+                if (seg == 1) {
+                    s1 += __shfl_xor(s1, 16); s2 += __shfl_xor(s2, 16); s1 += __shfl_xor(s1, 32); s2 += __shfl_xor(s2, 32);
+                    if (fq == 0) { float* vst = vstb + ((size_t)row * 8 + (pn & 1) * 4 + wc) * 2; vst[0] = s1; vst[1] = s2; }
+                }
             }
         }
-        asm volatile("s_waitcnt vmcnt(0)" ::: "memory");
-    }
+    }
+};
+__device__ void p_inproj(const Params& p, unsigned char* lds) {
+    InprojSched S; S.init(gridDim.x, blockIdx.x);
+    EpiInproj E{(bf16_t*)(p.ws + OFF_PROJ), (float*)(p.ws + OFF_VST)};
+    gemm_phase<EpiInproj, InprojSched>((LAS unsigned char*)lds, (const bf16_t*)(p.ws + OFF_HB), (const bf16_t*)(p.ws + OFF_WIN), S, E);
 }
 
 constexpr size_t OFF_STATS = 256 * 1024;
-__device__ void p_outproj(const Params& p, unsigned char* lds, const XcdBarrier& bar, const bool fused) {
-    const bf16_t* yb = (const bf16_t*)(p.ws + OFF_Y); const bf16_t* woutT = (const bf16_t*)(p.ws + OFF_WOUT); const float* mod = (const float*)(p.ws + OFF_MOD);
-    TileOrder ord; ord.init(NTOK, D_MODEL, gridDim.x, blockIdx.x);
-    for (int i = 0;; ++i) {
-        int pm, pn; if (!ord.next(i, pm, pn)) break;
-        f32x4 acc[2][2][4][2];
-        gemm_tile(yb, woutT, D_MODEL, pm * BM, pn * BM, (bf16_t*)lds, acc);
+struct OutprojSched { TileOrder ord;
+    __device__ void init(int G_, int c_) { ord.init(NTOK, D_MODEL, G_, c_); }
+    __device__ bool next(int i, GUnit& u) const { if (!ord.next(i, u.pm, u.pn)) return false; u.half = 0; u.hsel = 0; return true; } };
+struct EpiOutproj {
+    static constexpr bool PERM = false;
+    const float* x; float* out; const float* ln_g; const float* ln_b; unsigned char* ws; unsigned char* lds; const XcdBarrier* bar; bool fused;
+    __device__ __forceinline__ void operator()(f32x4 (&acc)[2][2][4][2], const GUnit& u) const {
+        const float* mod = (const float*)(ws + OFF_MOD); const int pm = u.pm, pn = u.pn;
         int tx = threadIdx.x; asm volatile("" : "+v"(tx));
         const int wid = tx >> 6, lane = tx & 63, wr = wid >> 2, wc = wid & 3, fr = lane & 15, fq = lane >> 4;
         const int b = (pm * BM) / SEQ; const int col0 = pn * BM + wc * 32 + fq * 4;
@@ -348,37 +421,32 @@
             for (int bj = 0; bj < 2; ++bj)
 #pragma unroll
                 for (int n = 0; n < 2; ++n) gate[bj][n] = *(const f32x4*)(mod + b * 3072 + 2048 + col0 + bj * HALF + n * 16);
-#pragma unroll
-            for (int ai = 0; ai < 2; ++ai) {
-                f32x4 xv[4][2][2];
+            f32x4 xa[4][2][2], xb[1][2][2];
+#define XLOAD(dst, ai_, m_) do { const size_t off_ = (size_t)(pm * BM + (ai_) * HALF + wr * 64 + (m_) * 16 + fr) * D_MODEL + col0; \
+                _Pragma("unroll") for (int bj = 0; bj < 2; ++bj) _Pragma("unroll") for (int n = 0; n < 2; ++n) dst[bj][n] = __builtin_nontemporal_load((const f32x4*)(x + off_ + bj * HALF + n * 16)); } while (0)
+#define XFMA(src, ai_, m_) do { _Pragma("unroll") for (int bj = 0; bj < 2; ++bj) _Pragma("unroll") for (int n = 0; n < 2; ++n) acc[ai_][bj][m_][n] = src[bj][n] * ALPHA + gate[bj][n] * acc[ai_][bj][m_][n]; } while (0)
+            XLOAD(xa[0], 0, 0); XLOAD(xa[1], 0, 1); XLOAD(xa[2], 0, 2); XLOAD(xa[3], 0, 3); XLOAD(xb[0], 1, 0);
+            XFMA(xa[0], 0, 0); XFMA(xa[1], 0, 1); XFMA(xa[2], 0, 2); XFMA(xa[3], 0, 3);
+            XLOAD(xa[0], 1, 1); XLOAD(xa[1], 1, 2); XLOAD(xa[2], 1, 3);
+            XFMA(xb[0], 1, 0); XFMA(xa[0], 1, 1); XFMA(xa[1], 1, 2); XFMA(xa[2], 1, 3);
+#undef XLOAD
+#undef XFMA
+        }
+        if (!fused) {
+#pragma unroll
+            for (int ai = 0; ai < 2; ++ai)
 #pragma unroll
                 for (int m = 0; m < 4; ++m) { const size_t off = (size_t)(pm * BM + ai * HALF + wr * 64 + m * 16 + fr) * D_MODEL + col0;
 #pragma unroll
                     for (int bj = 0; bj < 2; ++bj)
 #pragma unroll
-                        for (int n = 0; n < 2; ++n) xv[m][bj][n] = __builtin_nontemporal_load((const f32x4*)(p.x + off + bj * HALF + n * 16)); }
-#pragma unroll
-                for (int m = 0; m < 4; ++m)
-#pragma unroll
-                    for (int bj = 0; bj < 2; ++bj)
-#pragma unroll
-                        for (int n = 0; n < 2; ++n) acc[ai][bj][m][n] = xv[m][bj][n] * ALPHA + gate[bj][n] * acc[ai][bj][m][n];
-            } }
-        if (!fused) {
-#pragma unroll
-            for (int ai = 0; ai < 2; ++ai)
-#pragma unroll
-                for (int m = 0; m < 4; ++m) { const size_t off = (size_t)(pm * BM + ai * HALF + wr * 64 + m * 16 + fr) * D_MODEL + col0;
-#pragma unroll
-                    for (int bj = 0; bj < 2; ++bj)
-#pragma unroll
-                        for (int n = 0; n < 2; ++n) *(f32x4*)(p.out + off + bj * HALF + n * 16) = acc[ai][bj][m][n]; }
-            asm volatile("s_waitcnt vmcnt(0)" ::: "memory");
-            continue;
-        }
+                        for (int n = 0; n < 2; ++n) *(f32x4*)(out + off + bj * HALF + n * 16) = acc[ai][bj][m][n]; }
+            return;
+        }
+        asm volatile("s_waitcnt vmcnt(0)" ::: "memory"); __syncthreads();
         float* P = (float*)lds;
         float* S = (float*)(lds + 8192);
-        float* gstats = (float*)(p.ws + OFF_STATS);
+        float* gstats = (float*)(ws + OFF_STATS);
 #pragma unroll
         for (int ai = 0; ai < 2; ++ai)
 #pragma unroll
@@ -392,7 +460,7 @@
         __syncthreads();
         if (tx < 256) { const f32x4 a = *(const f32x4*)(P + tx * 8), c2 = *(const f32x4*)(P + tx * 8 + 4);
             float* gp = gstats + ((size_t)(pm * BM + tx) * 4 + pn) * 2; gp[0] = (a[0] + a[2]) + (c2[0] + c2[2]); gp[1] = (a[1] + a[3]) + (c2[1] + c2[3]); }
-        xcd_barrier(bar);
+        xcd_barrier(*bar);
         if (tx < 256) { const float* gp = gstats + (size_t)(pm * BM + tx) * 8; const f32x4 a = *(const f32x4*)gp, c2 = *(const f32x4*)(gp + 4);
             const float mean = ((a[0] + a[2]) + (c2[0] + c2[2])) * (1.0f / 1024.f); const float ex2 = ((a[1] + a[3]) + (c2[1] + c2[3])) * (1.0f / 1024.f);
             const float var = fmaxf(ex2 - mean * mean, 0.f); S[tx * 2] = mean; S[tx * 2 + 1] = 1.0f / sqrtf(var + LN_EPS); }
@@ -401,7 +469,7 @@
 #pragma unroll
             for (int bj = 0; bj < 2; ++bj)
 #pragma unroll
-                for (int n = 0; n < 2; ++n) { gg[bj][n] = *(const f32x4*)(p.ln_g + col0 + bj * HALF + n * 16); bb[bj][n] = *(const f32x4*)(p.ln_b + col0 + bj * HALF + n * 16); }
+                for (int n = 0; n < 2; ++n) { gg[bj][n] = *(const f32x4*)(ln_g + col0 + bj * HALF + n * 16); bb[bj][n] = *(const f32x4*)(ln_b + col0 + bj * HALF + n * 16); }
 #pragma unroll
             for (int ai = 0; ai < 2; ++ai)
 #pragma unroll
@@ -410,8 +478,13 @@
 #pragma unroll
                     for (int bj = 0; bj < 2; ++bj)
 #pragma unroll
-                        for (int n = 0; n < 2; ++n) __builtin_nontemporal_store((acc[ai][bj][m][n] - mean) * rstd * gg[bj][n] + bb[bj][n], (f32x4*)(p.out + off + bj * HALF + n * 16)); } }
-    }
+                        for (int n = 0; n < 2; ++n) __builtin_nontemporal_store((acc[ai][bj][m][n] - mean) * rstd * gg[bj][n] + bb[bj][n], (f32x4*)(out + off + bj * HALF + n * 16)); } }
+    }
+};
+__device__ void p_outproj(const Params& p, unsigned char* lds, const XcdBarrier& bar, const bool fused) {
+    OutprojSched S; S.init(gridDim.x, blockIdx.x);
+    EpiOutproj E{p.x, p.out, p.ln_g, p.ln_b, p.ws, lds, &bar, fused};
+    gemm_phase<EpiOutproj, OutprojSched>((LAS unsigned char*)lds, (const bf16_t*)(p.ws + OFF_Y), (const bf16_t*)(p.ws + OFF_WOUT), S, E);
 }
 
 constexpr int KROW = 72;
@@ -457,12 +530,14 @@
     asm volatile("" ::: "memory");
 }
 
+constexpr int WAVE_LDS = 14336;
+typedef short s16x4 __attribute__((ext_vector_type(4)));
 constexpr int VTROW = 40;
 __device__ __forceinline__ void attn_wave_item(const Params& p, unsigned char* lds, const int b, const int h, const int qblk) {
     const bf16_t* proj = (const bf16_t*)(p.ws + OFF_PROJ); bf16_t* yb = (bf16_t*)(p.ws + OFF_Y);
     int tid = threadIdx.x; asm volatile("" : "+v"(tid)); const int lane = tid & 63, wave = __builtin_amdgcn_readfirstlane(tid >> 6), c = lane & 31, hh = lane >> 5;
-    bf16_t* Kw = (bf16_t*)(lds + wave * 9728);
-    bf16_t* Vt = (bf16_t*)(lds + wave * 9728 + 4608);
+    bf16_t* Kw = (bf16_t*)(lds + wave * WAVE_LDS);
+    LAS unsigned char* Vw = (LAS unsigned char*)lds + wave * WAVE_LDS + 4608;
     const size_t tokbase = (size_t)b * SEQ; const int tq0 = qblk * 32;
     bf16x8 qf[4];
     { const bf16_t* qp = proj + (tokbase + tq0 + c) * NPROJ + C_Q + h * 64 + hh * 8;
@@ -475,7 +550,10 @@
         for (int jj = 0; jj < 8; ++jj) { const int key = 16 * ks2 + 8 * (jj >> 2) + 4 * hh + (jj & 3); uf[ks2][jj] = (key >= c) ? (_Float16)-1.0f : (_Float16)0.0f; }
     f32x16 o0 = bcast16(0.f), o1 = bcast16(0.f);
     float R = 0.f;
-    const int swr = ((c >> 3) & 3) << 3;
+    unsigned troff[2];
+    { const int blk = (lane >> 4) & 1, q = (lane & 15) >> 2, pp = lane & 3, sw = (q >> 1) & 1;
+#pragma unroll
+      for (int dt = 0; dt < 2; ++dt) troff[dt] = (unsigned)((4 * hh + q) * 128 + 64 * (dt ^ sw) + 16 * (2 * blk + (pp >> 1)) + 8 * (pp & 1)); }
     const int lkey = lane >> 3, lch = lane & 7;
     const bf16_t* kvbase = proj + (tokbase + lkey) * NPROJ + h * 64 + lch * 8;
     u32x4 kreg[4], vreg[4];
@@ -486,11 +564,9 @@
     for (int ks0 = tq0; ks0 >= 0; ks0 -= 32) {
         asm volatile("" ::: "memory");
 #pragma unroll
-        for (int j = 0; j < 4; ++j) { const int key = lkey + 8 * j; const int spk = ((key & ~12) | ((key & 4) << 1) | ((key & 8) >> 1)) ^ ((lch & 3) << 3);
+        for (int j = 0; j < 4; ++j) { const int key = lkey + 8 * j;
             *(u32x4*)(Kw + key * KROW + lch * 8) = kreg[j];
-            bf16_t* vp = Vt + (lch * 8) * VTROW + spk;
-#pragma unroll
-            for (int e = 0; e < 4; ++e) { vp[(2 * e) * VTROW] = (bf16_t)(vreg[j][e] & 0xffffu); vp[(2 * e + 1) * VTROW] = (bf16_t)(vreg[j][e] >> 16); } }
+            *(LAS u32x4*)(Vw + key * 128 + 16 * (lch ^ (((key >> 1) & 1) << 2))) = vreg[j]; }
         asm volatile("" ::: "memory");
         if (ks0 >= 32) {
 #pragma unroll
@@ -508,15 +584,18 @@
         e = __builtin_amdgcn_mfma_f32_32x32x16_f16(uf[0], lf[0], e, 0, 0, 0);
         e = __builtin_amdgcn_mfma_f32_32x32x16_f16(uf[1], lf[1], e, 0, 0, 0);
         bf16x8 pf[2]; exp_pack(e, pf);
-        { const float z0 = z[0]; const float cum0 = (z0 == -__builtin_inff()) ? R : (e[0] - z0); R = __shfl(cum0, c); }
+        { const float z0 = z[0]; const float cum0 = (z0 == -__builtin_inff()) ? R : (e[0] - z0); const auto rr = __builtin_amdgcn_permlane32_swap(__float_as_uint(cum0), __float_as_uint(cum0), false, false);
+          R = __uint_as_float(rr[0]); }
 #pragma unroll
         for (int ks2 = 0; ks2 < 2; ++ks2) {
-            const bf16x8 v0 = *(const bf16x8*)(Vt + (c) * VTROW + ((ks2 * 16 + hh * 8) ^ swr)), v1 = *(const bf16x8*)(Vt + (32 + c) * VTROW + ((ks2 * 16 + hh * 8) ^ swr));
+            const s16x4 t00 = __builtin_amdgcn_ds_read_tr16_b64_v4i16((LAS s16x4*)(Vw + troff[0] + ks2 * 2048)), t01 = __builtin_amdgcn_ds_read_tr16_b64_v4i16((LAS s16x4*)(Vw + troff[0] + ks2 * 2048 + 1024));
+            const s16x4 t10 = __builtin_amdgcn_ds_read_tr16_b64_v4i16((LAS s16x4*)(Vw + troff[1] + ks2 * 2048)), t11 = __builtin_amdgcn_ds_read_tr16_b64_v4i16((LAS s16x4*)(Vw + troff[1] + ks2 * 2048 + 1024));
+            const bf16x8 v0 = {t00[0], t00[1], t00[2], t00[3], t01[0], t01[1], t01[2], t01[3]}, v1 = {t10[0], t10[1], t10[2], t10[3], t11[0], t11[1], t11[2], t11[3]};
             o0 = __builtin_amdgcn_mfma_f32_32x32x16_bf16(v0, pf[ks2], o0, 0, 0, 0); o1 = __builtin_amdgcn_mfma_f32_32x32x16_bf16(v1, pf[ks2], o1, 0, 0, 0);
         }
         if (__builtin_amdgcn_ballot_w64(R > -140.0f) == 0ull) break;
     }
-    { float* reg = (float*)(lds + 77824 + wave * 4608);
+    { float* reg = (float*)(lds + wave * WAVE_LDS + 9728);
       const int t = lane >> 1, half = lane & 1; const size_t tok = tokbase + tq0 + t;
       const bf16_t* zp = proj + tok * NPROJ + C_ZB + h * 64 + half * 16; bf16_t* yp = yb + tok * D_MODEL + 512 + h * 64 + half * 16;
       u32x4 zz[2][2];
@@ -535,37 +614,24 @@
 __device__ __forceinline__ void sgu_item(const Params& p, unsigned char* lds, const int ch, const int hf) {
     const bf16_t* proj = (const bf16_t*)(p.ws + OFF_PROJ); bf16_t* yb = (bf16_t*)(p.ws + OFF_Y); const bf16_t* wsp = (const bf16_t*)(p.ws + OFF_WSP);
     int tid = threadIdx.x; asm volatile("" : "+v"(tid)); const int lane = tid & 63, wave = __builtin_amdgcn_readfirstlane(tid >> 6), c = lane & 31, hh = lane >> 5;
-    float* stats = (float*)(lds + 73728);
-    bf16_t* vw = (bf16_t*)(lds + wave * 8704);
+    bf16_t* vw = (bf16_t*)(lds + wave * WAVE_LDS);
     const size_t tok0 = (size_t)ch * CHUNK;
     const int g = hf * 4 + (wave >> 1), ct = wave & 1, ch0 = g * 64 + ct * 32;
-    u32x4 vv[2][4];
-#pragma unroll
-    for (int i = 0; i < 2; ++i) { const bf16_t* vp = proj + (tok0 + lane + 64 * i) * NPROJ + C_V + ch0;
-#pragma unroll
-        for (int j = 0; j < 4; ++j) vv[i][j] = *(const u32x4*)(vp + 8 * j); }
+    u32x4 vv[2][4]; f32x4 st[2][4];
+#pragma unroll
+    for (int i = 0; i < 2; ++i) { const bf16_t* vp = proj + (tok0 + lane + 64 * i) * NPROJ + C_V + ch0; const float* sp = (const float*)(p.ws + OFF_VST) + (tok0 + lane + 64 * i) * 16;
+#pragma unroll
+        for (int j = 0; j < 4; ++j) { vv[i][j] = *(const u32x4*)(vp + 8 * j); st[i][j] = *(const f32x4*)(sp + 4 * j); } }
     bf16x8 wf[20];
 #pragma unroll
     for (int tt = 0; tt < 4; ++tt) {
 #pragma unroll
         for (int ks = 0; ks < 2 * (tt + 1); ++ks) wf[tt * (tt + 1) + ks] = *(const bf16x8*)(wsp + ((size_t)(((g * 4 + tt) * 8 + ks) * 64 + lane)) * 8); }
-    { const int l16 = lane & 15, tq = lane >> 4;
-#pragma unroll
-      for (int it4 = 0; it4 < 4; ++it4) { const int token = wave * 16 + it4 * 4 + tq; const bf16_t* vp = proj + (tok0 + token) * NPROJ + C_V + l16 * 8; float s1 = 0.f, s2 = 0.f;
-          u32x4 w[4];
-#pragma unroll
-          for (int i = 0; i < 4; ++i) w[i] = *(const u32x4*)(vp + i * 128);
-#pragma unroll
-          for (int i = 0; i < 4; ++i)
-#pragma unroll
-              for (int e = 0; e < 4; ++e) { const float a = bflo(w[i][e]), bb = bfhi(w[i][e]); s1 += a + bb; s2 += a * a + bb * bb; }
-#pragma unroll
-          for (int o = 1; o < 16; o <<= 1) { s1 += __shfl_xor(s1, o); s2 += __shfl_xor(s2, o); }
-          const float mean = s1 * (1.0f / 512.f); const float var = fmaxf(s2 * (1.0f / 512.f) - mean * mean, 0.f);
-          if (l16 == 0) { stats[token * 2] = mean; stats[token * 2 + 1] = 1.0f / sqrtf(var + LN_EPS); } } }
-    __syncthreads();
-#pragma unroll
-    for (int i = 0; i < 2; ++i) { const int sidx = lane + 64 * i; const float mean = stats[sidx * 2], rstd = stats[sidx * 2 + 1];
+#pragma unroll
+    for (int i = 0; i < 2; ++i) { const int sidx = lane + 64 * i;
+        const float s1 = ((st[i][0][0] + st[i][0][2]) + (st[i][1][0] + st[i][1][2])) + ((st[i][2][0] + st[i][2][2]) + (st[i][3][0] + st[i][3][2]));
+        const float s2 = ((st[i][0][1] + st[i][0][3]) + (st[i][1][1] + st[i][1][3])) + ((st[i][2][1] + st[i][2][3]) + (st[i][3][1] + st[i][3][3]));
+        const float mean = s1 * (1.0f / 512.f); const float var = fmaxf(s2 * (1.0f / 512.f) - mean * mean, 0.f); const float rstd = 1.0f / sqrtf(var + LN_EPS);
 #pragma unroll
         for (int j = 0; j < 4; ++j)
 #pragma unroll
@@ -574,7 +640,7 @@
                 vw[cl * VROW + sidx] = f2bf(a); vw[(cl + 1) * VROW + sidx] = f2bf(bb); } }
     asm volatile("" ::: "memory");
     const bf16_t* vrow = vw + c * VROW + hh * 8;
-    float* reg = (float*)(lds + 74752 + wave * 4608);
+    float* reg = (float*)(lds + wave * WAVE_LDS + 9728);
 #pragma unroll
     for (int tt = 0; tt < 4; ++tt) {
         const float bs = p.b_sp[g * CHUNK + tt * 32 + c];
@@ -591,17 +657,20 @@
             o[2] = cvt_pk_bf16(bflo(zz[2]) * bflo(uu[2]) * b2[0], bfhi(zz[2]) * bfhi(uu[2]) * b2[1]); o[3] = cvt_pk_bf16(bflo(zz[3]) * bflo(uu[3]) * b2[2], bfhi(zz[3]) * bfhi(uu[3]) * b2[3]);
             *(u32x4*)(yp + 8 * q) = o; }
     }
-    __syncthreads();
+    asm volatile("" ::: "memory");
 }
 
 __device__ void p_mixers(const Params& p, unsigned char* lds) {
     const int wave = __builtin_amdgcn_readfirstlane((int)threadIdx.x >> 6);
+    const int sgu_step = (wave < 4) ? 0 : 2;
     for (int it = blockIdx.x; it < 256; it += gridDim.x) {
         const int xcd = it & 7, slot = it >> 3; const int bh = xcd * 8 + (slot >> 2), pr = slot & 3;
-        for (int u = 0; u < 2; ++u) attn_wave_item(p, lds, bh >> 3, bh & 7, (u ? pr : 7 - pr) * 8 + wave);
-    }
-    __syncthreads();
-    for (int it = blockIdx.x; it < 256; it += gridDim.x) sgu_item(p, lds, it >> 1, it & 1);
+        int u = 0;
+        for (int step = 0; step < 3; ++step) {
+            if (step == sgu_step) sgu_item(p, lds, it >> 1, it & 1);
+            else { attn_wave_item(p, lds, bh >> 3, bh & 7, (u ? pr : 7 - pr) * 8 + wave); ++u; }
+        }
+    }
 }
 
 __device__ void p_ln(const Params& p) {
@@ -630,7 +699,7 @@
     volatile LAS unsigned* st = (volatile LAS unsigned*)((LAS unsigned char*)lds + 131072);
     if (threadIdx.x == 0) { st[0] = 0u; st[1] = 0u; st[2] = 0u; st[3] = 0u; }
     __syncthreads();
-    const XcdBarrier bar = xcd_barrier_post((unsigned*)(p.ws + OFF_BAR), st);
+    const XcdBarrier bar = xcd_barrier_post(g_bar, st);
     if (p.pad == 0x7fffffff) cg::this_grid().sync();
     p0_prologue(p, lds); xcd_barrier(bar);
     p_hconv(p); xcd_barrier(bar);
@@ -639,6 +708,7 @@
     const bool fused = (gridDim.x == 256);
     p_outproj(p, lds, bar, fused);
     if (!fused) { xcd_barrier(bar); p_ln(p); }
+    xcd_barrier_retire(g_bar);
 }
 #else
 __global__ void __launch_bounds__(NT, 2) mega(Params p) { extern __shared__ __attribute__((aligned(16))) unsigned char lds[]; p0_prologue(p, lds); }
@@ -666,7 +736,6 @@
     p.sgu_g = (const float*)d_in[5]; p.sgu_b = (const float*)d_in[6]; p.w_sp = (const float*)d_in[7]; p.b_sp = (const float*)d_in[8]; p.w_out = (const float*)d_in[9];
     p.ln_g = (const float*)d_in[10]; p.ln_b = (const float*)d_in[11]; p.out = (float*)d_out; p.ws = (unsigned char*)d_ws; p.phase = 0; p.pad = 0;
 #if MODE == 0
-    (void)hipMemsetAsync((char*)d_ws + OFF_BAR, 0, XCD_BAR_WORDS * 4, stream);
     void* args[] = {&p};
     hipError_t e = hipLaunchCooperativeKernel((const void*)mega, dim3(grid_blocks), dim3(NT), args, LDS_BYTES, stream);
     if (e != hipSuccess) fprintf(stderr, "cooperative launch failed: %s (grid %d)\n", hipGetErrorString(e), grid_blocks);
```

New measurement: 290.9 us. -9.5%, faster.
